# Performance work log

Measured on AMD Instinct MI355X. Metric: run time of the kernel, lower is better.

The kernel has to match this reference:

```python
import jax
import jax.numpy as jnp
from jax import lax

D_MODEL = 1024
BATCH = 8
SEQ = 2048
DEPTH = 2

N_META = 16
RMS_EPS = 1e-6
LN_EPS = 1e-5
D_A = D_MODEL // 2
D_B = D_MODEL // 2
CONV_A_WIDTH = 31
CONV_B_WIDTH = 3
EVEN_COLS = 2 * D_A + 3 * D_B
HEAD_DIM = 64
N_Q_HEADS = 8
N_KV_HEADS = 2
GQA_GROUP = N_Q_HEADS // N_KV_HEADS
D_ATT = N_Q_HEADS * HEAD_DIM
D_KV = N_KV_HEADS * HEAD_DIM
WINDOW = 128
BLOCK = 128
ROPE_THETA = 10000.0
RWKV_HEAD = 64
D_R = D_MODEL // 2
N_R_HEADS = D_R // RWKV_HEAD
LORA_W = 64
LORA_A = 64
LORA_G = 128
RWKV_GN_EPS = 64e-5
ATT_COLS = D_ATT + 2 * D_KV
RWKV_COLS = 3 * D_R + LORA_W + LORA_A + LORA_G
ODD_COLS = ATT_COLS + RWKV_COLS
D_FF = 2816
FF_CONV_WIDTH = 3
NEG_INF = -1e30


def rms_norm(x, g):
    xf = x.astype(jnp.float32)
    y = xf * lax.rsqrt(jnp.mean(xf * xf, axis=-1, keepdims=True) + RMS_EPS)
    return (y * g.astype(jnp.float32)).astype(x.dtype)


def layer_norm(x, g, b):
    xf = x.astype(jnp.float32)
    mu = jnp.mean(xf, axis=-1, keepdims=True)
    var = jnp.mean(jnp.square(xf - mu), axis=-1, keepdims=True)
    y = (xf - mu) * lax.rsqrt(var + LN_EPS)
    return (y * g.astype(jnp.float32) + b.astype(jnp.float32)).astype(x.dtype)


def causal_dwconv(x, w):
    k_width, ch = w.shape
    return lax.conv_general_dilated(
        x, w[:, None, :].astype(x.dtype), window_strides=(1,),
        padding=[(k_width - 1, 0)], dimension_numbers=('NWC', 'WIO', 'NWC'),
        feature_group_count=ch)


def rope(x, pos):
    half = x.shape[-1] // 2
    inv = ROPE_THETA ** (-jnp.arange(half, dtype=jnp.float32) / half)
    ang = pos.astype(jnp.float32)[:, None] * inv[None, :]
    cos = jnp.cos(ang)[None, :, None, :]
    sin = jnp.sin(ang)[None, :, None, :]
    xf = x.astype(jnp.float32)
    x1, x2 = xf[..., :half], xf[..., half:]
    return jnp.concatenate([x1 * cos - x2 * sin, x2 * cos + x1 * sin], axis=-1).astype(x.dtype)


def conformer_conv_group(a_val, a_gate, conv_w, ln_g, ln_b):
    u = a_val * jax.nn.sigmoid(a_gate)
    u = causal_dwconv(u, conv_w)
    return jax.nn.silu(layer_norm(u, ln_g, ln_b))


def short_conv_group(gate_b, gate_c, x_in, conv_w):
    return gate_b * causal_dwconv(gate_c * x_in, conv_w)


def even_mixer(h, w_in, conv_a, ln_a_g, ln_a_b, conv_b, w_out):
    p = h @ w_in
    a_val, a_gate, g_b, g_c, x_in = jnp.split(
        p, [D_A, 2 * D_A, 2 * D_A + D_B, 2 * D_A + 2 * D_B], axis=-1)
    y = jnp.concatenate([conformer_conv_group(a_val, a_gate, conv_a, ln_a_g, ln_a_b),
                         short_conv_group(g_b, g_c, x_in, conv_b)], axis=-1)
    return y @ w_out


def swa_sink_attention(q, k, v, sinks):
    bsz, t_len = q.shape[:2]
    pad = BLOCK - N_META
    t_pad = t_len + pad
    nb = t_pad // BLOCK
    padt = lambda z: jnp.pad(z, ((0, 0), (pad, 0), (0, 0), (0, 0)))
    qb = padt(q).reshape(bsz, nb, BLOCK, N_KV_HEADS, GQA_GROUP, HEAD_DIM)
    kb = padt(k).reshape(bsz, nb, BLOCK, N_KV_HEADS, HEAD_DIM)
    vb = padt(v).reshape(bsz, nb, BLOCK, N_KV_HEADS, HEAD_DIM)

    def band(z):
        prev = jnp.pad(z, ((0, 0), (1, 0), (0, 0), (0, 0), (0, 0)))[:, :-1]
        return jnp.concatenate([prev, z], axis=2)

    k_band, v_band = band(kb), band(vb)
    k_meta, v_meta = k[:, :N_META], v[:, :N_META]
    scale = HEAD_DIM ** -0.5
    s_band = jnp.einsum('bnqkgd,bnskd->bnkgqs', qb, k_band).astype(jnp.float32) * scale
    s_meta = jnp.einsum('bnqkgd,bmkd->bnkgqm', qb, k_meta).astype(jnp.float32) * scale

    blk0 = jnp.arange(nb)[:, None] * BLOCK
    t_pos = blk0 + jnp.arange(BLOCK)[None, :]
    s_pos = blk0 - BLOCK + jnp.arange(2 * BLOCK)[None, :]
    dist = t_pos[:, :, None] - s_pos[:, None, :]
    band_ok = (s_pos[:, None, :] >= BLOCK) & (dist >= 0) & (dist < WINDOW)
    meta_ok = (pad + jnp.arange(N_META))[None, None, :] <= t_pos[:, :, None]
    s_band = jnp.where(band_ok[None, :, None, None], s_band, NEG_INF)
    s_meta = jnp.where(meta_ok[None, :, None, None], s_meta, NEG_INF)
    s_sink = jnp.broadcast_to(
        sinks.astype(jnp.float32).reshape(1, 1, N_KV_HEADS, GQA_GROUP, 1, 1),
        s_band.shape[:-1] + (1,))
    prob = jax.nn.softmax(jnp.concatenate([s_band, s_meta, s_sink], axis=-1), axis=-1)
    p_band = prob[..., :2 * BLOCK].astype(v.dtype)
    p_meta = prob[..., 2 * BLOCK:2 * BLOCK + N_META].astype(v.dtype)
    out = (jnp.einsum('bnkgqs,bnskd->bnqkgd', p_band, v_band)
           + jnp.einsum('bnkgqm,bmkd->bnqkgd', p_meta, v_meta))
    return out.reshape(bsz, t_pad, D_ATT)[:, pad:]


def wkv7_scan(r, w, k, v, a, b):
    bsz, _, nh, n = r.shape

    def step(s, inp):
        r_t, w_t, k_t, v_t, a_t, b_t = inp
        sa = jnp.einsum('bhij,bhj->bhi', s, a_t)
        s = s * w_t[:, :, None, :] + sa[..., None] * b_t[:, :, None, :] + v_t[..., None] * k_t[:, :, None, :]
        return s, jnp.einsum('bhij,bhj->bhi', s, r_t)

    xs = tuple(jnp.moveaxis(z, 1, 0) for z in (r, w, k, v, a, b))
    s0 = jnp.zeros((bsz, nh, n, n), jnp.float32)
    _, y = lax.scan(step, s0, xs)
    return jnp.moveaxis(y, 0, 1)


def rwkv7_group(pr, mu, w0, w2, a0, a2, g2, k_k, k_a, r_k, lnx_g, lnx_b):
    f32 = jnp.float32
    bsz, t_len, _ = pr.shape
    pr = pr.astype(f32)
    prev = jnp.pad(pr, ((0, 0), (1, 0), (0, 0)))[:, :-1]
    pr = pr + (prev - pr) * mu.astype(f32)
    r, k, v, wd, ad, gd = jnp.split(
        pr, [D_R, 2 * D_R, 3 * D_R, 3 * D_R + LORA_W, 3 * D_R + LORA_W + LORA_A], axis=-1)
    w_log = -jax.nn.softplus(-(w0.astype(f32) + jnp.tanh(wd) @ w2.astype(f32))) - 0.5
    decay = jnp.exp(-jnp.exp(w_log))
    alpha = jax.nn.sigmoid(a0.astype(f32) + ad @ a2.astype(f32))
    g = jax.nn.sigmoid(gd) @ g2.astype(f32)
    heads = lambda z: z.reshape(bsz, t_len, N_R_HEADS, RWKV_HEAD)
    kk = heads(k * k_k.astype(f32))
    kk = kk / jnp.maximum(jnp.sqrt(jnp.sum(kk * kk, axis=-1, keepdims=True)), 1e-12)
    k = k * (1.0 + (alpha - 1.0) * k_a.astype(f32))
    r_h, k_h, v_h, a_h = heads(r), heads(k), heads(v), heads(alpha)
    y = wkv7_scan(r_h, heads(decay), k_h, v_h, -kk, kk * a_h)
    mean = jnp.mean(y, axis=-1, keepdims=True)
    var = jnp.mean(jnp.square(y - mean), axis=-1, keepdims=True)
    y = ((y - mean) * lax.rsqrt(var + RWKV_GN_EPS)).reshape(bsz, t_len, D_R)
    y = y * lnx_g.astype(f32) + lnx_b.astype(f32)
    bonus = jnp.sum(r_h * k_h * r_k.astype(f32), axis=-1, keepdims=True) * v_h
    y = y + bonus.reshape(bsz, t_len, D_R)
    return y * g


def odd_mixer(h, w_in, sinks, mu, w0, w2, a0, a2, g2, k_k, k_a, r_k, lnx_g, lnx_b, w_out):
    bsz, t_len, _ = h.shape
    p = h @ w_in
    q = p[..., :D_ATT].reshape(bsz, t_len, N_Q_HEADS, HEAD_DIM)
    k = p[..., D_ATT:D_ATT + D_KV].reshape(bsz, t_len, N_KV_HEADS, HEAD_DIM)
    v = p[..., D_ATT + D_KV:ATT_COLS].reshape(bsz, t_len, N_KV_HEADS, HEAD_DIM)
    pos = jnp.arange(t_len)
    y_att = swa_sink_attention(rope(q, pos), rope(k, pos), v, sinks)
    y_rwkv = rwkv7_group(p[..., ATT_COLS:], mu, w0, w2, a0, a2, g2, k_k, k_a, r_k, lnx_g, lnx_b)
    y = jnp.concatenate([y_att.astype(h.dtype), y_rwkv.astype(h.dtype)], axis=-1)
    return y @ w_out


def conv_glu(h, w_up, conv_w, conv_b, w_down):
    u = h @ w_up
    gate, val = u[..., :D_FF], u[..., D_FF:]
    gate = causal_dwconv(gate, conv_w) + conv_b.astype(h.dtype)
    return (jax.nn.silu(gate) * val) @ w_down


def setup_inputs(seed: int = 0) -> dict:
    key = jax.random.key(seed)
    ks = iter(jax.random.split(key, 32))
    f32 = jnp.float32
    nrm = lambda shape, s: jax.random.normal(next(ks), shape, f32) * s
    uni = lambda shape, lo, hi: jax.random.uniform(next(ks), shape, f32, lo, hi)
    ne = (DEPTH + 1) // 2
    no = DEPTH // 2
    return {
        'x': nrm((BATCH, SEQ, D_MODEL), 1.0),
        'meta_tokens': nrm((N_META, D_MODEL), 1.0),
        'norm_mix': 1.0 + nrm((DEPTH, D_MODEL), 0.02),
        'norm_ffn': 1.0 + nrm((DEPTH, D_MODEL), 0.02),
        'norm_final': 1.0 + nrm((D_MODEL,), 0.02),
        'ev_w_in': nrm((ne, D_MODEL, EVEN_COLS), D_MODEL ** -0.5),
        'ev_conv_a': nrm((ne, CONV_A_WIDTH, D_A), CONV_A_WIDTH ** -0.5),
        'ev_ln_a_g': 1.0 + nrm((ne, D_A), 0.02),
        'ev_ln_a_b': nrm((ne, D_A), 0.02),
        'ev_conv_b': nrm((ne, CONV_B_WIDTH, D_B), CONV_B_WIDTH ** -0.5),
        'ev_w_out': nrm((ne, D_A + D_B, D_MODEL), (D_A + D_B) ** -0.5),
        'od_w_in': nrm((no, D_MODEL, ODD_COLS), D_MODEL ** -0.5),
        'od_sinks': nrm((no, N_Q_HEADS), 0.5),
        'od_mu': uni((no, RWKV_COLS), 0.0, 1.0),
        'od_w0': uni((no, D_R), -6.0, -1.0),
        'od_w2': nrm((no, LORA_W, D_R), 0.1),
        'od_a0': nrm((no, D_R), 0.1),
        'od_a2': nrm((no, LORA_A, D_R), 0.1),
        'od_g2': nrm((no, LORA_G, D_R), LORA_G ** -0.5),
        'od_k_k': 0.85 + nrm((no, D_R), 0.02),
        'od_k_a': 1.0 + nrm((no, D_R), 0.02),
        'od_r_k': nrm((no, N_R_HEADS, RWKV_HEAD), 0.1),
        'od_lnx_g': 1.0 + nrm((no, D_R), 0.02),
        'od_lnx_b': nrm((no, D_R), 0.02),
        'od_w_out': nrm((no, D_ATT + D_R, D_MODEL), (D_ATT + D_R) ** -0.5),
        'ff_w_up': nrm((DEPTH, D_MODEL, 2 * D_FF), D_MODEL ** -0.5),
        'ff_conv': nrm((DEPTH, FF_CONV_WIDTH, D_FF), FF_CONV_WIDTH ** -0.5),
        'ff_conv_b': nrm((DEPTH, D_FF), 0.02),
        'ff_w_down': nrm((DEPTH, D_FF, D_MODEL), D_FF ** -0.5),
    }


def reference(x, meta_tokens, norm_mix, norm_ffn, norm_final,
              ev_w_in, ev_conv_a, ev_ln_a_g, ev_ln_a_b, ev_conv_b, ev_w_out,
              od_w_in, od_sinks, od_mu, od_w0, od_w2, od_a0, od_a2, od_g2,
              od_k_k, od_k_a, od_r_k, od_lnx_g, od_lnx_b, od_w_out,
              ff_w_up, ff_conv, ff_conv_b, ff_w_down):
    bsz = x.shape[0]
    meta = jnp.broadcast_to(meta_tokens[None].astype(x.dtype), (bsz, N_META, D_MODEL))
    h = jnp.concatenate([meta, x], axis=1)
    for i in range(DEPTH):
        hn = rms_norm(h, norm_mix[i])
        j = i // 2
        if i % 2 == 0:
            h = h + even_mixer(hn, ev_w_in[j], ev_conv_a[j], ev_ln_a_g[j], ev_ln_a_b[j],
                               ev_conv_b[j], ev_w_out[j])
        else:
            h = h + odd_mixer(hn, od_w_in[j], od_sinks[j], od_mu[j], od_w0[j], od_w2[j],
                              od_a0[j], od_a2[j], od_g2[j], od_k_k[j], od_k_a[j], od_r_k[j],
                              od_lnx_g[j], od_lnx_b[j], od_w_out[j])
        h = h + conv_glu(rms_norm(h, norm_ffn[i]), ff_w_up[i], ff_conv[i], ff_conv_b[i], ff_w_down[i])
    return rms_norm(h, norm_final)[:, N_META:]
```

## Files before the change

kernel.hip:

```cpp
#include <hip/hip_runtime.h>
#include <hip/hip_cooperative_groups.h>
#include <cstdio>
#include <cstdint>
namespace cg = cooperative_groups;

#ifndef MK_N_LAUNCHES
#define MK_N_LAUNCHES 1
#endif

constexpr int NB = 8, SEQ = 2048, NMETA = 16, TT = SEQ + NMETA, DM = 1024;
constexpr int MR = NB * SEQ;
constexpr int MP = MR + 256;
constexpr int DFF = 2816, FCH = 1408;
constexpr int NIN = 2560;
constexpr int PRW = 1792;

constexpr size_t EO_PART = (size_t)1 << 20, EO_HM = (size_t)89 << 20, EO_EDGE_G = EO_HM + (size_t)MP * DFF * 2, EO_EDGE_V = EO_EDGE_G + (size_t)65 * 2 * DFF * 4, EO_HALO = EO_EDGE_V + (size_t)65 * 2 * DFF * 4;
namespace pg8 {
#define PG8_LAS __attribute__((address_space(3)))
typedef unsigned short bf16_t;
typedef short bf16x8 __attribute__((ext_vector_type(8)));
typedef float f32x4 __attribute__((ext_vector_type(4)));
typedef unsigned u32x4 __attribute__((ext_vector_type(4)));
constexpr int BM = 256, BK = 64, HALF = 128, HTB = HALF * BK * 2  , STAGE_BYTES = 8 * HTB, NXCD = 8, WGM = 8;

__host__ __device__ __forceinline__ int lds_byte(int r, int c) { const int st = (r >> 4) * 2 + (c >> 5), rr = r & 15, cc = c & 31, ob = rr * 64 + cc * 2; return st * 1024 + (ob ^ (((ob >> 9) & 1) << 5)); }
__host__ __device__ __forceinline__ void stage_rc(int b, int& R, int& C) { const int st = b / 1024, sb = b % 1024, swz = sb ^ (((sb >> 9) & 1) << 5); R = (st >> 1) * 16 + swz / 64; C = (st & 1) * 32 + (swz % 64) / 2; }
__host__ __device__ __forceinline__ int perm32(int rho) { const int n = rho >> 4, i = rho & 15; return 8 * (i >> 2) + 4 * n + (i & 3); }

struct Unit { int pm, pn; };
struct Gemm { const bf16_t* A; const bf16_t* Bt; int M, N, K, lda, ldb; };

struct StaticOrder {
    int nM, nN, nwg, G, c;
    __host__ __device__ void init(int M, int N, int G_, int c_) { nM = M / BM; nN = N / BM; nwg = nM * nN; G = G_; c = c_; }
    __host__ __device__ bool next(int i, Unit& u) const {
        const long L = (long)i * G + c; if (L >= nwg) return false;
        int wgid = (int)L; { const int q = nwg / NXCD, r = nwg % NXCD, xcd = wgid % NXCD, off = wgid / NXCD; wgid = (xcd < r ? xcd * (q + 1) : r * (q + 1) + (xcd - r) * q) + off; }
        const int nig = WGM * nN, gid = wgid / nig, fm = gid * WGM, gsz = (nM - fm) < WGM ? (nM - fm) : WGM;
        u.pm = fm + ((wgid % nig) % gsz); u.pn = (wgid % nig) / gsz; return true;
    }
    __device__ __forceinline__ void a_ready(const Unit&) const {}
    __device__ __forceinline__ void done(const Unit&) const {}
};

__device__ __forceinline__ unsigned cvt_pk_bf16(float lo, float hi) { unsigned r; asm volatile("v_cvt_pk_bf16_f32 %0, %1, %2" : "=v"(r) : "v"(lo), "v"(hi)); return r; }
__device__ __forceinline__ u32x4 pack8(const f32x4 a, const f32x4 b) { u32x4 w; w.x = cvt_pk_bf16(a[0], a[1]); w.y = cvt_pk_bf16(a[2], a[3]); w.z = cvt_pk_bf16(b[0], b[1]); w.w = cvt_pk_bf16(b[2], b[3]); return w; }
__device__ __forceinline__ float sigmoidf_(float x) { return __builtin_amdgcn_rcpf(1.0f + __expf(-x)); }
__device__ __forceinline__ f32x4 sig4(const f32x4 x) { return (f32x4){sigmoidf_(x[0]), sigmoidf_(x[1]), sigmoidf_(x[2]), sigmoidf_(x[3])}; }
__device__ __forceinline__ float row_rstd(const float* part, int row) {
    const f32x4* p = (const f32x4*)(part + (size_t)row * 16); const f32x4 a = p[0], b = p[1], c = p[2], d = p[3];
    const float s = ((a[0] + a[1]) + (a[2] + a[3])) + ((b[0] + b[1]) + (b[2] + b[3])) + ((c[0] + c[1]) + (c[2] + c[3])) + ((d[0] + d[1]) + (d[2] + d[3]));
    return rsqrtf(s * (1.0f / 1024.0f) + 1e-6f);
}
__device__ __forceinline__ int tpos_of_row(int row) { return row < MR ? (NMETA + (row & (SEQ - 1))) : (row < MR + NMETA ? row - MR : 0); }

struct EpiIn0 {
    static constexpr bool PERM = true, AFTER_DRAIN = false;
    bf16_t* U; bf16_t* WC; bf16_t* GB; const float* part;
    __device__ __forceinline__ void operator()(const f32x4 (&acc)[2][2][4][2], const Unit& u, int wr, int wc, int fr, int fq) const {
        const int row0 = u.pm * BM + wr * 64 + fr;
#pragma unroll
        for (int ai = 0; ai < 2; ++ai)
#pragma unroll
            for (int m = 0; m < 4; ++m) {
                const int row = row0 + ai * HALF + m * 16; const float rs = row_rstd(part, row);
                if (u.pn < 8) {
                    bf16_t* dst = (u.pn < 4 ? U : WC) + (size_t)row * 512 + (u.pn & 3) * 128 + wc * 32 + 8 * fq;
                    const f32x4 a0 = acc[ai][0][m][0] * rs, a1 = acc[ai][0][m][1] * rs, b0 = acc[ai][1][m][0] * rs, b1 = acc[ai][1][m][1] * rs;
                    f32x4 o0, o1;
                    if (u.pn < 4) { o0 = a0 * sig4(b0); o1 = a1 * sig4(b1); } else { o0 = a0 * b0; o1 = a1 * b1; }
                    *(u32x4*)dst = pack8(o0, o1);
                } else {
#pragma unroll
                    for (int bj = 0; bj < 2; ++bj) { bf16_t* dst = GB + (size_t)row * 512 + (u.pn - 8) * 256 + bj * HALF + wc * 32 + 8 * fq;
                        *(u32x4*)dst = pack8(acc[ai][bj][m][0] * rs, acc[ai][bj][m][1] * rs); }
                }
            }
    }
};
struct EpiRes {
    static constexpr bool PERM = true, AFTER_DRAIN = false;
    const float* base; float* out; float* hmeta; bf16_t* Abuf; float* part; int mode; int in_nat, out_nat;
    __device__ __forceinline__ void operator()(const f32x4 (&acc)[2][2][4][2], const Unit& u, int wr, int wc, int fr, int fq) const {
        const size_t tb = (size_t)(u.pm * 4 + u.pn) * 65536; const int wl = ((wr * 4 + wc) * 64 + fq * 16 + fr) * 8;
#pragma unroll
        for (int ai = 0; ai < 2; ++ai)
#pragma unroll
            for (int m = 0; m < 4; ++m) {
                const int lr = wr * 64 + fr + ai * HALF + m * 16, row = u.pm * BM + lr; float ss = 0.f;
#pragma unroll
                for (int bj = 0; bj < 2; ++bj) { const int col = u.pn * BM + bj * HALF + wc * 32 + 8 * fq;
                    const size_t nat = (size_t)row * DM + col, blk = tb + (size_t)(((ai * 4 + m) * 2 + bj) * 4096) + wl;
                    const float* ip = base + (in_nat ? nat : blk); float* op = out + (out_nat ? nat : blk);
                    f32x4 h0 = *(const f32x4*)ip, h1 = *(const f32x4*)(ip + 4);
                    h0 += acc[ai][bj][m][0]; h1 += acc[ai][bj][m][1];
                    *(f32x4*)op = h0; *(f32x4*)(op + 4) = h1;
                    if (mode) { ss += (h0[0] * h0[0] + h0[1] * h0[1]) + (h0[2] * h0[2] + h0[3] * h0[3]) + (h1[0] * h1[0] + h1[1] * h1[1]) + (h1[2] * h1[2] + h1[3] * h1[3]);
                        *(u32x4*)(Abuf + (size_t)row * DM + col) = pack8(h0, h1); } }
                if (mode) { ss += __shfl_xor(ss, 16); ss += __shfl_xor(ss, 32); if (fq == 0) part[(size_t)row * 16 + u.pn * 4 + wc] = ss; }
            }
    }
};
__device__ __forceinline__ float dpp_ror1(float x) { return __builtin_bit_cast(float, __builtin_amdgcn_update_dpp(0, __builtin_bit_cast(int, x), 0x121, 0xF, 0xF, false)); }
__device__ __forceinline__ float dpp_ror2(float x) { return __builtin_bit_cast(float, __builtin_amdgcn_update_dpp(0, __builtin_bit_cast(int, x), 0x122, 0xF, 0xF, false)); }
__device__ __forceinline__ f32x4 ror1_4(const f32x4 v) { return (f32x4){dpp_ror1(v[0]), dpp_ror1(v[1]), dpp_ror1(v[2]), dpp_ror1(v[3])}; }
__device__ __forceinline__ f32x4 ror2_4(const f32x4 v) { return (f32x4){dpp_ror2(v[0]), dpp_ror2(v[1]), dpp_ror2(v[2]), dpp_ror2(v[3])}; }
__device__ __forceinline__ f32x4 silu4(const f32x4 z) { return z * sig4(z); }
struct EpiUpConv {
    static constexpr bool PERM = true, AFTER_DRAIN = false;
    unsigned char* ws; const float* cw; const float* cb;
    __device__ __forceinline__ void operator()(const f32x4 (&acc)[2][2][4][2], const Unit& u, int wr, int wc, int fr, int fq) const {
        bf16_t* HM = (bf16_t*)(ws + EO_HM); float* EDGE_G = (float*)(ws + EO_EDGE_G); float* EDGE_V = (float*)(ws + EO_EDGE_V); float* HALO = (float*)(ws + EO_HALO); const float* part = (const float*)(ws + EO_PART);
        const int c0 = u.pn * 128 + wc * 32 + 8 * fq, row0 = u.pm * BM + wr * 64 + fr;
        PG8_LAS f32x4* X = (PG8_LAS f32x4*)131072;
        if (fr >= 14) {
#pragma unroll
            for (int ai = 0; ai < 2; ++ai) { const float rs = row_rstd(part, row0 + ai * HALF + 48); const int sidx = ((((2 * ai + wr) * 2 + (fr - 14)) * 4 + wc) * 4 + fq) * 2; X[sidx] = acc[ai][0][3][0] * rs; X[sidx + 1] = acc[ai][0][3][1] * rs;
                if (ai == 1 && u.pm < 64 && wr == 1) { float* hp = HALO + ((size_t)(u.pm * 2 + (fr - 14))) * 2816 + c0; *(f32x4*)hp = acc[1][0][3][0] * rs; *(f32x4*)(hp + 4) = acc[1][0][3][1] * rs; } }
            if (u.pm == 64 && wr == 0) { const float rs = row_rstd(part, row0); float* hp = HALO + ((size_t)(64 * 2 + (fr - 14))) * 2816 + c0; *(f32x4*)hp = acc[0][0][0][0] * rs; *(f32x4*)(hp + 4) = acc[0][0][0][1] * rs; }
        }
        asm volatile("s_waitcnt lgkmcnt(0)\n\ts_barrier" ::: "memory");
        const f32x4 w0a = *(const f32x4*)(cw + c0), w0b = *(const f32x4*)(cw + c0 + 4), w1a = *(const f32x4*)(cw + 2816 + c0), w1b = *(const f32x4*)(cw + 2816 + c0 + 4),
                    w2a = *(const f32x4*)(cw + 5632 + c0), w2b = *(const f32x4*)(cw + 5632 + c0 + 4), bba = *(const f32x4*)(cb + c0), bbb = *(const f32x4*)(cb + c0 + 4);
#pragma unroll
        for (int ai = 0; ai < 2; ++ai) {
            const int sg = 2 * ai + wr;
            f32x4 x15a = (f32x4){0.f, 0.f, 0.f, 0.f}, x15b = x15a, x14a = x15a, x14b = x15a;
            if (sg > 0 && fr < 2) { const int b15 = ((((sg - 1) * 2 + 1) * 4 + wc) * 4 + fq) * 2, b14 = ((((sg - 1) * 2 + 0) * 4 + wc) * 4 + fq) * 2; x15a = X[b15]; x15b = X[b15 + 1]; x14a = X[b14]; x14b = X[b14 + 1]; }
            f32x4 q1a = x15a, q1b = x15b, q2a = x14a, q2b = x14b;
#pragma unroll
            for (int m = 0; m < 4; ++m) {
                const int row = row0 + ai * HALF + m * 16; const float rs = row_rstd(part, row);
                const f32x4 ga = acc[ai][0][m][0] * rs, gb = acc[ai][0][m][1] * rs;
                const f32x4 r1a = ror1_4(ga), r1b = ror1_4(gb), r2a = ror2_4(ga), r2b = ror2_4(gb);
                f32x4 p1a = r1a, p1b = r1b, p2a = r2a, p2b = r2b;
                if (m > 0) { if (fr < 1) { p1a = q1a; p1b = q1b; } if (fr < 2) { p2a = q2a; p2b = q2b; } }
                else { if (fr == 0) { p1a = x15a; p1b = x15b; p2a = x14a; p2b = x14b; } else if (fr == 1) { p2a = x15a; p2b = x15b; } }
                q1a = r1a; q1b = r1b; q2a = r2a; q2b = r2b;
                const f32x4 va = acc[ai][1][m][0] * rs, vb = acc[ai][1][m][1] * rs;
                if (sg == 0 && m == 0 && fr < 2) {
                    float* eg = EDGE_G + ((size_t)(u.pm * 2 + fr)) * 2816 + c0; float* ev = EDGE_V + ((size_t)(u.pm * 2 + fr)) * 2816 + c0;
                    *(f32x4*)eg = ga; *(f32x4*)(eg + 4) = gb; *(f32x4*)ev = va; *(f32x4*)(ev + 4) = vb;
                } else {
                    const f32x4 za = w0a * p2a + w1a * p1a + w2a * ga + bba, zb = w0b * p2b + w1b * p1b + w2b * gb + bbb;
                    *(u32x4*)(HM + (size_t)row * 2816 + c0) = pack8(silu4(za) * va, silu4(zb) * vb);
                }
                asm volatile("" ::: "memory");
            }
        }
    }
};
struct EpiIn1 {
    static constexpr bool PERM = true, AFTER_DRAIN = false;
    bf16_t* Q; bf16_t* KB; bf16_t* VB; bf16_t* PR; const float* part; const float* ropec; const float* ropes;
    __device__ __forceinline__ void operator()(const f32x4 (&acc)[2][2][4][2], const Unit& u, int wr, int wc, int fr, int fq) const {
        const int row0 = u.pm * BM + wr * 64 + fr;
#pragma unroll
        for (int ai = 0; ai < 2; ++ai)
#pragma unroll
            for (int m = 0; m < 4; ++m) {
                const int row = row0 + ai * HALF + m * 16; const float rs = row_rstd(part, row);
                if (u.pn >= 3) {
#pragma unroll
                    for (int bj = 0; bj < 2; ++bj) *(u32x4*)(PR + (size_t)row * PRW + (u.pn - 3) * 256 + bj * HALF + wc * 32 + 8 * fq) = pack8(acc[ai][bj][m][0] * rs, acc[ai][bj][m][1] * rs);
                } else {
                    const f32x4 a0 = acc[ai][0][m][0] * rs, a1 = acc[ai][0][m][1] * rs, b0 = acc[ai][1][m][0] * rs, b1 = acc[ai][1][m][1] * rs;
                    if (u.pn == 2 && wc >= 2) {
                        bf16_t* dst = VB + (size_t)row * 128 + (wc - 2) * 64 + 8 * fq;
                        *(u32x4*)dst = pack8(a0, a1); *(u32x4*)(dst + 32) = pack8(b0, b1);
                    } else {
                        const int t = tpos_of_row(row);
                        const f32x4 c0 = *(const f32x4*)(ropec + t * 32 + 8 * fq), c1 = *(const f32x4*)(ropec + t * 32 + 8 * fq + 4);
                        const f32x4 s0 = *(const f32x4*)(ropes + t * 32 + 8 * fq), s1 = *(const f32x4*)(ropes + t * 32 + 8 * fq + 4);
                        const f32x4 x0 = a0 * c0 - b0 * s0, x1 = a1 * c1 - b1 * s1, y0 = b0 * c0 + a0 * s0, y1 = b1 * c1 + a1 * s1;
                        bf16_t* dst = (u.pn == 2) ? KB + (size_t)row * 128 + wc * 64 + 8 * fq : Q + (size_t)row * 512 + (u.pn * 4 + wc) * 64 + 8 * fq;
                        *(u32x4*)dst = pack8(x0, x1); *(u32x4*)(dst + 32) = pack8(y0, y1);
                    }
                }
            }
    }
};

template <class Epi, class Sched, bool ALIGN_EPI = false, bool SP2 = false, int CK = 0, int CLDA = 0, int CLDB = 0>
__device__ __forceinline__ void gemm_phase(PG8_LAS unsigned char* lds, const Gemm g, const Sched& S, const Epi& E, const int tid_in) {
    int tid_ = tid_in; asm volatile("" : "+v"(tid_));
    const int tid = tid_, wid = __builtin_amdgcn_readfirstlane(tid >> 6), lane = tid & 63, wr = wid >> 2, wc = wid & 3, fr = lane & 15, fq = lane >> 4;
    const int K = CK ? CK : g.K, nt = K / BK; const int lda_ = CLDA ? CLDA : g.lda, ldb_ = CLDB ? CLDB : g.ldb;
    unsigned voffA[2], voffB[2];
#pragma unroll
    for (int i = 0; i < 2; ++i) { int R, C; stage_rc(tid * 16 + i * 8192, R, C); const int Rb = Epi::PERM ? ((R & ~31) + perm32(R & 31)) : R;
        voffA[i] = (unsigned)(R * lda_ + C) * 2u; voffB[i] = (unsigned)(Rb * ldb_ + C) * 2u; }
    const size_t kstep = (size_t)(BK * 2);
    const size_t hstepA = (size_t)HALF * lda_ * 2, hstepB = (size_t)HALF * ldb_ * 2;
    const size_t tstepA = 2 * hstepA, tstepB = 2 * hstepB;
    const unsigned ldsw = (unsigned)wid * 1024u;
    const int aoff = lds_byte(wr * 64 + fr, fq * 8), boff = lds_byte(wc * 32 + fr, fq * 8);
#define PG8_SA(b, h) (((b) * 2 + (h)) * HTB)
#define PG8_SB(b, h) ((4 + (b) * 2 + (h)) * HTB)
#define PG8_STAGE(bufoff, gbase, voff) do { _Pragma("unroll") for (int _i = 0; _i < 2; ++_i) \
        __builtin_amdgcn_global_load_lds((const unsigned*)((const char*)(gbase) + (voff)[_i]), (PG8_LAS unsigned*)(lds + (bufoff) + ldsw + _i * 8192), 16, 0, 0); } while (0)
#define PG8_LDA(dst, b, h) do { _Pragma("unroll") for (int m = 0; m < 4; ++m) _Pragma("unroll") for (int k = 0; k < 2; ++k) dst[m][k] = *(const PG8_LAS bf16x8*)(lds + PG8_SA(b, h) + aoff + m * 2048 + k * 1024); } while (0)
#define PG8_LDB(dst, b, h) do { _Pragma("unroll") for (int n = 0; n < 2; ++n) _Pragma("unroll") for (int k = 0; k < 2; ++k) dst[n][k] = *(const PG8_LAS bf16x8*)(lds + PG8_SB(b, h) + boff + n * 2048 + k * 1024); } while (0)
#define PG8_MMA(ai, bj, At, Bt) do { __builtin_amdgcn_s_setprio(1); _Pragma("unroll") for (int m = 0; m < 4; ++m) _Pragma("unroll") for (int n = 0; n < 2; ++n) _Pragma("unroll") for (int k = 0; k < 2; ++k) \
        acc[ai][bj][m][n] = __builtin_amdgcn_mfma_f32_16x16x32_bf16(Bt[n][k], At[m][k], acc[ai][bj][m][n], 0, 0, 0); __builtin_amdgcn_s_setprio(0); } while (0)
#define PG8_WAIT_V(n) asm volatile("s_waitcnt vmcnt(" #n ")" ::: "memory")
#define PG8_WAIT_L(n) asm volatile("s_waitcnt lgkmcnt(" #n ")" ::: "memory")
#define PG8_BAR __builtin_amdgcn_s_barrier()
#define PG8_SCHED __builtin_amdgcn_sched_barrier(0)
    Unit cur, nxt; int ui = 0;
    if (!S.next(0, cur)) return;
    f32x4 acc[2][2][4][2];
#pragma unroll
    for (int a = 0; a < 2; ++a)
#pragma unroll
        for (int b = 0; b < 2; ++b)
#pragma unroll
            for (int m = 0; m < 4; ++m)
#pragma unroll
                for (int n = 0; n < 2; ++n) acc[a][b][m][n] = (f32x4){0.f, 0.f, 0.f, 0.f};
    bf16x8 At[4][2], B0[2][2], B1[2][2];
    const char* cA = (const char*)g.A + (size_t)cur.pm * tstepA; const char* cB = (const char*)g.Bt + (size_t)cur.pn * tstepB;
    S.a_ready(cur);
    if constexpr (SP2) {
        PG8_STAGE(PG8_SB(0, 0), cB, voffB); PG8_STAGE(PG8_SB(0, 1), cB + hstepB, voffB); PG8_STAGE(PG8_SA(0, 0), cA, voffA); PG8_STAGE(PG8_SA(0, 1), cA + hstepA, voffA);
        if (wr == 1) PG8_BAR;
        PG8_WAIT_V(2); PG8_BAR;
        PG8_STAGE(PG8_SB(1, 0), cB + kstep, voffB); PG8_STAGE(PG8_SA(1, 0), cA + kstep, voffA); PG8_STAGE(PG8_SB(1, 1), cB + hstepB + kstep, voffB);
        PG8_WAIT_V(6); PG8_BAR;
    } else {
        PG8_STAGE(PG8_SB(0, 0), cB, voffB); PG8_STAGE(PG8_SA(0, 0), cA, voffA); PG8_STAGE(PG8_SB(0, 1), cB + hstepB, voffB); PG8_STAGE(PG8_SA(0, 1), cA + hstepA, voffA);
        if (wr == 1) PG8_BAR;
        PG8_WAIT_V(4); PG8_BAR;
        PG8_STAGE(PG8_SB(1, 0), cB + kstep, voffB); PG8_STAGE(PG8_SA(1, 0), cA + kstep, voffA); PG8_STAGE(PG8_SB(1, 1), cB + hstepB + kstep, voffB);
        PG8_WAIT_V(6); PG8_BAR;
    }
    for (;;) {
        const bool has_next = S.next(ui + 1, nxt);
        const char* nA = has_next ? (const char*)g.A + (size_t)nxt.pm * tstepA : cA; const char* nB = has_next ? (const char*)g.Bt + (size_t)nxt.pn * tstepB : cB;
        for (int t = 0; t < nt; t += 2) {
            const bool last = (t == nt - 2);
            const char* a1 = cA + (size_t)(t + 1) * kstep;
            const char* a2 = last ? nA : cA + (size_t)(t + 2) * kstep; const char* b2 = last ? nB : cB + (size_t)(t + 2) * kstep;
            const char* a3 = a2 + kstep; const char* b3 = b2 + kstep;
            if (last && has_next) S.a_ready(nxt);
            if constexpr (SP2) {
            PG8_LDB(B0, 0, 0); PG8_LDB(B1, 0, 1); PG8_SCHED; PG8_LDA(At, 0, 0); PG8_STAGE(PG8_SA(1, 1), a1 + hstepA, voffA);
            PG8_WAIT_V(8); PG8_WAIT_L(0); PG8_BAR; PG8_MMA(0, 0, At, B0); PG8_MMA(0, 1, At, B1); PG8_BAR; PG8_SCHED;
            PG8_LDA(At, 0, 1); PG8_STAGE(PG8_SB(0, 0), b2, voffB); PG8_STAGE(PG8_SB(0, 1), b2 + hstepB, voffB); PG8_STAGE(PG8_SA(0, 0), a2, voffA);
            PG8_WAIT_V(8); PG8_WAIT_L(0); PG8_BAR; PG8_MMA(1, 0, At, B0); PG8_MMA(1, 1, At, B1); PG8_BAR; PG8_SCHED;
            PG8_LDB(B0, 1, 0); PG8_LDB(B1, 1, 1); PG8_SCHED; PG8_LDA(At, 1, 0); PG8_STAGE(PG8_SA(0, 1), a2 + hstepA, voffA);
            PG8_WAIT_V(8); PG8_WAIT_L(0); PG8_BAR; PG8_MMA(0, 0, At, B0); PG8_MMA(0, 1, At, B1); PG8_BAR; PG8_SCHED;
            PG8_LDA(At, 1, 1); PG8_STAGE(PG8_SB(1, 0), b3, voffB); PG8_STAGE(PG8_SB(1, 1), b3 + hstepB, voffB); PG8_STAGE(PG8_SA(1, 0), a3, voffA);
            PG8_WAIT_V(8); PG8_WAIT_L(0); PG8_BAR; PG8_MMA(1, 0, At, B0); PG8_MMA(1, 1, At, B1); PG8_BAR; PG8_SCHED;
            } else {
            PG8_LDB(B0, 0, 0); PG8_SCHED; PG8_LDA(At, 0, 0); PG8_STAGE(PG8_SA(1, 1), a1 + hstepA, voffA);
            PG8_WAIT_L(8); PG8_BAR; PG8_WAIT_L(0); PG8_MMA(0, 0, At, B0); PG8_BAR; PG8_SCHED;
            PG8_LDB(B1, 0, 1); PG8_STAGE(PG8_SB(0, 0), b2, voffB);
            PG8_BAR; PG8_WAIT_L(0); PG8_MMA(0, 1, At, B1); PG8_BAR;
            PG8_LDA(At, 0, 1); PG8_STAGE(PG8_SA(0, 0), a2, voffA);
            PG8_BAR; PG8_WAIT_L(0); PG8_MMA(1, 0, At, B0); PG8_BAR; PG8_SCHED;
            PG8_STAGE(PG8_SB(0, 1), b2 + hstepB, voffB);
            PG8_WAIT_V(6); PG8_BAR; PG8_MMA(1, 1, At, B1); PG8_BAR;
            PG8_LDB(B0, 1, 0); PG8_SCHED; PG8_LDA(At, 1, 0); PG8_STAGE(PG8_SA(0, 1), a2 + hstepA, voffA);
            PG8_WAIT_L(8); PG8_BAR; PG8_WAIT_L(0); PG8_MMA(0, 0, At, B0); PG8_BAR; PG8_SCHED;
            PG8_LDB(B1, 1, 1); PG8_STAGE(PG8_SB(1, 0), b3, voffB);
            PG8_BAR; PG8_WAIT_L(0); PG8_MMA(0, 1, At, B1); PG8_BAR;
            PG8_LDA(At, 1, 1); PG8_STAGE(PG8_SA(1, 0), a3, voffA);
            PG8_BAR; PG8_WAIT_L(0); PG8_MMA(1, 0, At, B0); PG8_BAR; PG8_SCHED;
            PG8_STAGE(PG8_SB(1, 1), b3 + hstepB, voffB);
            PG8_WAIT_V(6); PG8_BAR; PG8_MMA(1, 1, At, B1); PG8_BAR;
            }
        }
        if constexpr (ALIGN_EPI) { if (wr == 0) PG8_BAR; }
        if constexpr (!Epi::AFTER_DRAIN) { E(acc, cur, wr, wc, fr, fq); S.done(cur); }
        if (!has_next) break;
#pragma unroll
        for (int a = 0; a < 2; ++a)
#pragma unroll
            for (int b = 0; b < 2; ++b)
#pragma unroll
                for (int m = 0; m < 4; ++m)
#pragma unroll
                    for (int n = 0; n < 2; ++n) acc[a][b][m][n] = (f32x4){0.f, 0.f, 0.f, 0.f};
        cur = nxt; cA = nA; cB = nB; ++ui;
        if constexpr (ALIGN_EPI) { if (wr == 1) PG8_BAR; }
    }
    PG8_WAIT_V(0);
    if constexpr (!ALIGN_EPI) { if (wr == 0) PG8_BAR; }
    PG8_BAR;
    if constexpr (Epi::AFTER_DRAIN) { E.fused(acc, cur, wr, wc, fr, fq, lds, wid, lane); S.done(cur); }
#undef PG8_SA
#undef PG8_SB
#undef PG8_STAGE
#undef PG8_LDA
#undef PG8_LDB
#undef PG8_MMA
#undef PG8_WAIT_V
#undef PG8_WAIT_L
#undef PG8_BAR
#undef PG8_SCHED
}
}

constexpr int NWAVES = 8, NTHR = 512;
constexpr int LDS_BYTES = 147456;
#define GAS __attribute__((address_space(1)))
#define LAS __attribute__((address_space(3)))
typedef unsigned short bf16;
typedef unsigned v4u __attribute__((ext_vector_type(4)));
typedef unsigned v2u __attribute__((ext_vector_type(2)));
typedef float f32x4 __attribute__((ext_vector_type(4)));
typedef float f32x2 __attribute__((ext_vector_type(2)));
typedef float f32x16 __attribute__((ext_vector_type(16)));
typedef short bf16x8 __attribute__((ext_vector_type(8)));
typedef short s16x4 __attribute__((ext_vector_type(4)));

constexpr size_t MiB = 1u << 20;
constexpr size_t WS_CTL = 0;
constexpr size_t WS_PART = 1 * MiB;
constexpr size_t WS_ROPE = 3 * MiB;
constexpr size_t WS_HMETA = 4 * MiB;
constexpr size_t WS_LORA = 5 * MiB;
constexpr size_t WS_W = 6 * MiB;
constexpr size_t W_IN0 = WS_W, W_OUT0 = W_IN0 + (size_t)NIN * DM * 2, W_UP0 = W_OUT0 + (size_t)DM * DM * 2, W_DN0 = W_UP0 + (size_t)2 * DFF * DM * 2,
                 W_IN1 = W_DN0 + (size_t)DM * DFF * 2, W_OUT1 = W_IN1 + (size_t)NIN * DM * 2, W_UP1 = W_OUT1 + (size_t)DM * DM * 2, W_DN1 = W_UP1 + (size_t)2 * DFF * DM * 2,
                 W_END = W_DN1 + (size_t)DM * DFF * 2;
constexpr size_t WS_A = 56 * MiB;
constexpr size_t WS_R = 89 * MiB;
static_assert(W_END <= WS_A && WS_A + (size_t)MP * DM * 2 <= WS_R, "ws map");
constexpr size_t R_U = WS_R, R_WC = R_U + (size_t)MP * 512 * 2, R_GB = R_WC + (size_t)MP * 512 * 2, R_Y0 = R_GB + (size_t)MP * 512 * 2;
constexpr size_t R_HM = WS_R, R_EDGE_G = R_HM + (size_t)MP * DFF * 2, R_EDGE_V = R_EDGE_G + (size_t)65 * 2 * DFF * 4, R_HALO = R_EDGE_V + (size_t)65 * 2 * DFF * 4, R_FFN_END = R_HALO + (size_t)65 * 2 * DFF * 4;
constexpr size_t R_Q = WS_R, R_KB = R_Q + (size_t)MP * 512 * 2, R_VB = R_KB + (size_t)MP * 128 * 2, R_PR = R_VB + (size_t)MP * 128 * 2, R_Y1 = R_PR + (size_t)MP * PRW * 2, R_L1_END = R_Y1 + (size_t)MP * DM * 2;
constexpr size_t WS_END = 256 * MiB;
constexpr size_t WS_HFIN = 184 * MiB;
static_assert(EO_PART == WS_PART && EO_HM == R_HM && EO_EDGE_G == R_EDGE_G && EO_EDGE_V == R_EDGE_V && EO_HALO == R_HALO, "epilogue offsets");
static_assert(R_FFN_END <= WS_HFIN && WS_HFIN + (size_t)MR * DM * 4 <= WS_END, "final stream buffer");
static_assert(R_FFN_END <= WS_END && R_L1_END <= WS_END && R_Y0 + (size_t)MP * DM * 2 <= WS_END, "ws map 2");

#define LDS_WAIT() asm volatile("s_waitcnt lgkmcnt(0)" ::: "memory")
__device__ __forceinline__ unsigned f2bf(float f) { unsigned u = __builtin_bit_cast(unsigned, f); return (u + 0x7fffu + ((u >> 16) & 1u)) >> 16; }
__device__ __forceinline__ unsigned pk2(float lo, float hi) { return f2bf(lo) | (f2bf(hi) << 16); }
__device__ __forceinline__ float bf2f(unsigned short v) { return __builtin_bit_cast(float, (unsigned)v << 16); }
__device__ __forceinline__ float bflo(unsigned w) { return __builtin_bit_cast(float, w << 16); }
__device__ __forceinline__ float bfhi(unsigned w) { return __builtin_bit_cast(float, w & 0xffff0000u); }
__device__ __forceinline__ float sigm(float x) { return __builtin_amdgcn_rcpf(1.0f + __expf(-x)); }
__device__ __forceinline__ float dppf(float x, int ctrl_sel) {
    const int v = __builtin_bit_cast(int, x); int r;
    if (ctrl_sel == 0) r = __builtin_amdgcn_update_dpp(v, v, 0xB1, 0xF, 0xF, false);
    else if (ctrl_sel == 1) r = __builtin_amdgcn_update_dpp(v, v, 0x4E, 0xF, 0xF, false);
    else if (ctrl_sel == 2) r = __builtin_amdgcn_update_dpp(v, v, 0x141, 0xF, 0xF, false);
    else r = __builtin_amdgcn_update_dpp(v, v, 0x140, 0xF, 0xF, false);
    return __builtin_bit_cast(float, r);
}
__device__ __forceinline__ float sum16(float x) { x += dppf(x, 0); x += dppf(x, 1); x += dppf(x, 2); x += dppf(x, 3); return x; }

__device__ __forceinline__ void sum16x2(float& x0, float& x1) {
    asm volatile("s_nop 1\n\t"
        "v_add_f32_dpp %0, %0, %0 quad_perm:[1,0,3,2] row_mask:0xf bank_mask:0xf\n\t"
        "v_add_f32_dpp %1, %1, %1 quad_perm:[1,0,3,2] row_mask:0xf bank_mask:0xf\n\t"
        "s_nop 0\n\t"
        "v_add_f32_dpp %0, %0, %0 quad_perm:[2,3,0,1] row_mask:0xf bank_mask:0xf\n\t"
        "v_add_f32_dpp %1, %1, %1 quad_perm:[2,3,0,1] row_mask:0xf bank_mask:0xf\n\t"
        "s_nop 0\n\t"
        "v_add_f32_dpp %0, %0, %0 row_half_mirror row_mask:0xf bank_mask:0xf\n\t"
        "v_add_f32_dpp %1, %1, %1 row_half_mirror row_mask:0xf bank_mask:0xf\n\t"
        "s_nop 0\n\t"
        "v_add_f32_dpp %0, %0, %0 row_mirror row_mask:0xf bank_mask:0xf\n\t"
        "v_add_f32_dpp %1, %1, %1 row_mirror row_mask:0xf bank_mask:0xf\n\t"
        "s_nop 1"
        : "+v"(x0), "+v"(x1));
}
__device__ __forceinline__ float sum32(float x) { x = sum16(x); x += __shfl_xor(x, 16); return x; }
__device__ __forceinline__ float wave_sum(float v) {
#pragma unroll
    for (int o = 1; o < 64; o <<= 1) v += __shfl_xor(v, o);
    return v;
}
__device__ __forceinline__ int row_of(int b, int t) { return t >= NMETA ? b * SEQ + (t - NMETA) : MR + t; }


#define XB_TMO      128
#define XB_XCNT(j)  (256  + 64 * (j))
#define XB_XSUB(j)  (1280 + 64 * (j))
#define XB_XGEN(j)  (2304 + 64 * (j))
#define XB_TOP      3328
#define XB_TOPGEN   3392
#define XCD_BAR_WORDS 3456
#define XB_SPIN_CAP (1u << 18)
constexpr int LDSCTL_OFF = 147328, MISC_OFF = LDSCTL_OFF;
__device__ __forceinline__ unsigned xb_ld(unsigned* p)              { return __hip_atomic_load(p, __ATOMIC_RELAXED, __HIP_MEMORY_SCOPE_AGENT); }
__device__ __forceinline__ unsigned xb_add(unsigned* p, unsigned v) { return __hip_atomic_fetch_add(p, v, __ATOMIC_RELAXED, __HIP_MEMORY_SCOPE_AGENT); }
__device__ __forceinline__ unsigned xb_xcc_id() { return (unsigned)__builtin_amdgcn_s_getreg((3 << 11) | 20) & 0xFu; }
#define XB_SPIN(cond, bar) do { unsigned _sp = 0; while (cond) { __builtin_amdgcn_s_sleep(1); \
    if ((++_sp & 255u) == 0u) { if (xb_ld(&(bar)[XB_TMO])) break; if (_sp > XB_SPIN_CAP) { atomicAdd(&(bar)[XB_TMO], 1u); break; } } } } while (0)
__device__ __forceinline__ void xcd_barrier_complete(unsigned* bar, unsigned x, unsigned& nloc, unsigned& nx) {
    const unsigned G = gridDim.x * gridDim.y * gridDim.z;
    unsigned sum, cnt, mine, sp = 0u;
    for (;;) {
        sum = 0u; cnt = 0u; mine = 0u;
#pragma unroll
        for (unsigned j = 0; j < 16; ++j) { const unsigned c = xb_ld(&bar[XB_XCNT(j)]); sum += c; cnt += (c > 0u) ? 1u : 0u; mine = (j == x) ? c : mine; }
        if (sum == G) break;
        __builtin_amdgcn_s_sleep(1);
        if ((++sp & 255u) == 0u) { if (xb_ld(&bar[XB_TMO])) break; if (sp > XB_SPIN_CAP) { atomicAdd(&bar[XB_TMO], 1u); break; } }
    }
    nloc = mine > 0u ? mine : 1u; nx = cnt > 0u ? cnt : 1u;
}
__device__ __forceinline__ void xcd_barrier(unsigned* bar, volatile LAS unsigned* st, bool t0) {
    asm volatile("s_waitcnt vmcnt(0)" ::: "memory");
    __syncthreads();
    if (t0) {
        const unsigned x = xb_xcc_id();
        __builtin_amdgcn_s_waitcnt(0);
        unsigned nloc = st[0], nx = st[1];
        if (nloc == 0u) { xcd_barrier_complete(bar, x, nloc, nx); st[0] = nloc; st[1] = nx; }
        const unsigned old = xb_add(&bar[XB_XSUB(x)], 1u);
        const unsigned gen = old / nloc;
        if (old + 1u == (gen + 1u) * nloc) {
            __builtin_amdgcn_fence(__ATOMIC_RELEASE, "agent");
            asm volatile("s_waitcnt vmcnt(0)" ::: "memory");
            const unsigned og = xb_add(&bar[XB_TOP], 1u);
            const unsigned tg = og / nx;
            if (og + 1u == (tg + 1u) * nx) xb_add(&bar[XB_TOPGEN], 1u);
            else XB_SPIN(xb_ld(&bar[XB_TOPGEN]) == tg, bar);
            __builtin_amdgcn_fence(__ATOMIC_ACQUIRE, "agent");
            xb_add(&bar[XB_XGEN(x)], 1u);
            asm volatile("s_waitcnt vmcnt(0)" ::: "memory");
        } else {
            XB_SPIN(xb_ld(&bar[XB_XGEN(x)]) == gen, bar);
            __builtin_amdgcn_fence(__ATOMIC_ACQUIRE, "agent");
            asm volatile("s_waitcnt vmcnt(0)" ::: "memory");
        }
    }
    __syncthreads();
}

struct Args { const float* in[29]; float* out; unsigned char* ws; int ph_lo, ph_hi; };
typedef const __attribute__((address_space(4))) Args CArgs;

struct Frame {
    LAS unsigned char* lds; int tid, lane, wave, G, wg;
    float* out; unsigned char* ws;
};

__device__ __forceinline__ int colmap(int kind, int d) {
    if (kind == 0) return d;
    const int tile = d >> 8, bj = (d >> 7) & 1, cc = d & 127;
    if (kind == 1) {
        if (tile < 4) return (bj ? 512 : 0) + 128 * tile + cc;
        if (tile < 8) return (bj ? 2048 : 1536) + 128 * (tile - 4) + cc;
        return 1024 + (d - 2048);
    }
    if (kind == 2) return (bj ? DFF : 0) + 128 * tile + cc;
    const int w = cc >> 5, dd = cc & 31;
    if (tile < 2) return 64 * (4 * tile + w) + 32 * bj + dd;
    if (tile == 2) return (w < 2 ? 512 + 64 * w : 640 + 64 * (w - 2)) + 32 * bj + dd;
    return d;
}
__device__ __forceinline__ void p0_transpose_item(const float* W, int K, int N, bf16* WT, const float* gvec, int kind, LAS float* scr, int item, int nblk, int lane) {
    const int kb = item / nblk, db = item % nblk, k0 = 64 * kb, d0 = 32 * db, n0 = colmap(kind, d0);
#pragma unroll 8
    for (int i = 0; i < 32; ++i) { const int kk = 2 * i + (lane >> 5); float v = W[(size_t)(k0 + kk) * N + n0 + (lane & 31)]; if (gvec) v *= gvec[k0 + kk]; scr[kk * 33 + (lane & 31)] = v; }
    LDS_WAIT(); asm volatile("" ::: "memory");
    const int c = lane & 7;
#pragma unroll
    for (int j = 0; j < 4; ++j) { const int n = (lane >> 3) + 8 * j; const LAS float* s = scr + (8 * c) * 33 + n;
        v4u o; o.x = pk2(s[0 * 33], s[1 * 33]); o.y = pk2(s[2 * 33], s[3 * 33]); o.z = pk2(s[4 * 33], s[5 * 33]); o.w = pk2(s[6 * 33], s[7 * 33]);
        *(GAS v4u*)(WT + (size_t)(d0 + n) * K + k0 + 8 * c) = o; }
    LDS_WAIT(); asm volatile("" ::: "memory");
}
__device__ __forceinline__ void p0_job(Frame& F, LAS float* scr, int gw, int NGW, int& base, const float* W, int K, int N, size_t dst, const float* g, int kind) {
    const int nblk = N / 32, nitems = (K / 64) * nblk;
    int it = gw - (base % NGW); if (it < 0) it += NGW;
    for (; it < nitems; it += NGW) p0_transpose_item(W, K, N, (bf16*)(F.ws + dst), g, kind, scr, it, nblk, F.lane);
    base += nitems;
}
__device__ __forceinline__ void p0_prologue(Frame& F, CArgs& A) {
    LAS float* scr = (LAS float*)(F.lds + F.wave * 16384);
    const int gw = F.wg * NWAVES + F.wave, NGW = F.G * NWAVES, lane = F.lane;
    unsigned char* ws = F.ws;
    const float* norm_mix = A.in[2]; const float* norm_ffn = A.in[3];
    int base = 0;
    p0_job(F, scr, gw, NGW, base, A.in[5], DM, NIN, W_IN0, norm_mix, 1);
    p0_job(F, scr, gw, NGW, base, A.in[10], DM, DM, W_OUT0, nullptr, 0);
    p0_job(F, scr, gw, NGW, base, A.in[25], DM, 2 * DFF, W_UP0, norm_ffn, 2);
    p0_job(F, scr, gw, NGW, base, A.in[28], DFF, DM, W_DN0, nullptr, 0);
    p0_job(F, scr, gw, NGW, base, A.in[11], DM, NIN, W_IN1, norm_mix + DM, 3);
    p0_job(F, scr, gw, NGW, base, A.in[24], DM, DM, W_OUT1, nullptr, 0);
    p0_job(F, scr, gw, NGW, base, A.in[25] + (size_t)DM * 2 * DFF, DM, 2 * DFF, W_UP1, norm_ffn + DM, 2);
    p0_job(F, scr, gw, NGW, base, A.in[28] + (size_t)DFF * DM, DFF, DM, W_DN1, nullptr, 0);
    p0_job(F, scr, gw, NGW, base, A.in[15], 64, 512, WS_LORA, nullptr, 0);
    p0_job(F, scr, gw, NGW, base, A.in[17], 64, 512, WS_LORA + 512 * 64 * 2, nullptr, 0);
    p0_job(F, scr, gw, NGW, base, A.in[18], 128, 512, WS_LORA + 2 * 512 * 64 * 2, nullptr, 0);
    const float* x = A.in[0]; const float* meta = A.in[1];
    bf16* A0 = (bf16*)(ws + WS_A); float* part = (float*)(ws + WS_PART); float* hmeta = (float*)(ws + WS_HMETA);
    for (int row = gw; row < MP; row += NGW) {
        float* pp = part + (size_t)row * 16;
        if (row < MR + NMETA) {
            const float* src = row < MR ? x + (size_t)row * DM : meta + (size_t)(row - MR) * DM;
            float ss = 0.f;
#pragma unroll
            for (int j = 0; j < 4; ++j) { const f32x4 v = *(const GAS f32x4*)(src + j * 256 + lane * 4); ss += (v[0] * v[0] + v[1] * v[1]) + (v[2] * v[2] + v[3] * v[3]);
                v2u o; o.x = pk2(v[0], v[1]); o.y = pk2(v[2], v[3]); *(GAS v2u*)(A0 + (size_t)row * DM + j * 256 + lane * 4) = o;
                if (row >= MR) *(GAS f32x4*)(hmeta + (size_t)(row - MR) * DM + j * 256 + lane * 4) = v; }
            ss = wave_sum(ss);
            if (lane < 16) pp[lane] = lane == 0 ? ss : 0.f;
        } else {
            if (lane < 16) pp[lane] = 0.f;
#pragma unroll
            for (int j = 0; j < 4; ++j) { float zf; asm volatile("v_mov_b32 %0, 0" : "=v"(zf)); *(GAS f32x4*)(hmeta + (size_t)(row - MR) * DM + j * 256 + lane * 4) = (f32x4){zf, zf, zf, zf}; }
        }
    }
    float* rc = (float*)(ws + WS_ROPE); float* rsn = rc + TT * 32;
    for (int i = gw * 64 + lane; i < TT * 32; i += NGW * 64) {
        const int t = i >> 5, d = i & 31;
        const float inv = exp2f(-(float)d * (13.287712379549449f / 32.0f));
        const float ang = (float)t * inv;
        const float rev = ang * 0.15915494309189535f; const float a = (rev - floorf(rev)) * 6.283185307179586f;
        rc[i] = __cosf(a); rsn[i] = __sinf(a);
    }
}

__device__ __forceinline__ void conv0_phase(Frame& F, CArgs& A) {
    const bf16* U = (const bf16*)(F.ws + R_U); const bf16* WC = (const bf16*)(F.ws + R_WC); const bf16* GB = (const bf16*)(F.ws + R_GB); bf16* Y0 = (bf16*)(F.ws + R_Y0);
    const float* conv_a = A.in[6]; const float* ln_g = A.in[7]; const float* ln_b = A.in[8]; const float* conv_b = A.in[9];
    const int half = F.tid >> 8, ht = F.tid & 255, c0 = 2 * ht;
    LAS float* tile = (LAS float*)(F.lds + half * 40960);
    LAS float* stats = (LAS float*)(F.lds + half * 40960 + 32768);
    float wa[31][2];
#pragma unroll
    for (int j = 0; j < 31; ++j) { const f32x2 w = *(const f32x2*)(conv_a + j * 512 + c0); wa[j][0] = w.x; wa[j][1] = w.y; }
    float wb[3][2];
#pragma unroll
    for (int j = 0; j < 3; ++j) { const f32x2 w = *(const f32x2*)(conv_b + j * 512 + c0); wb[j][0] = w.x; wb[j][1] = w.y; }
    const f32x2 lg = *(const f32x2*)(ln_g + c0), lb = *(const f32x2*)(ln_b + c0);
    const int NU = NB * 128 + 1;
    const int nhu = 2 * F.G;
    for (int u0 = 0; u0 < NU; u0 += nhu) {
        const int u = u0 + F.wg * 2 + half; const bool act = u < NU;
        int b = 0, t0 = 0; if (act) { if (u == NB * 128) { b = 0; t0 = 0; } else { b = u >> 7; t0 = 16 + 16 * (u & 127); } }
        if (act) {
            unsigned uin[46];
#pragma unroll
            for (int i = 0; i < 46; ++i) { const int t = t0 - 30 + i; uin[i] = t >= 0 ? *(const unsigned*)(U + (size_t)row_of(b, t) * 512 + c0) : 0u; }
#pragma unroll
            for (int o = 0; o < 16; ++o) { float a0 = 0.f, a1 = 0.f;
#pragma unroll
                for (int j = 0; j < 31; ++j) { a0 += wa[j][0] * bflo(uin[o + j]); a1 += wa[j][1] * bfhi(uin[o + j]); }
                *(LAS f32x2*)(tile + o * 512 + c0) = (f32x2){a0, a1}; }
        }
        __syncthreads();
        if (act) {
            const int tok = ht >> 4, q = ht & 15; float s = 0.f, ss = 0.f;
#pragma unroll
            for (int i = 0; i < 8; ++i) { const f32x4 v = *(const LAS f32x4*)(tile + tok * 512 + i * 64 + q * 4); s += (v[0] + v[1]) + (v[2] + v[3]); ss += (v[0] * v[0] + v[1] * v[1]) + (v[2] * v[2] + v[3] * v[3]); }
            s = sum16(s); ss = sum16(ss);
            if (q == 0) { const float mu = s * (1.f / 512.f); float var = ss * (1.f / 512.f) - mu * mu; var = var < 0.f ? 0.f : var; stats[tok * 2] = mu; stats[tok * 2 + 1] = rsqrtf(var + 1e-5f); }
        }
        __syncthreads();
        if (act) {
            unsigned win[18];
#pragma unroll
            for (int i = 0; i < 18; ++i) { const int t = t0 - 2 + i; win[i] = t >= 0 ? *(const unsigned*)(WC + (size_t)row_of(b, t) * 512 + c0) : 0u; }
#pragma unroll
            for (int o = 0; o < 16; ++o) {
                const int row = row_of(b, t0 + o);
                const f32x2 v = *(const LAS f32x2*)(tile + o * 512 + c0); const float mu = stats[o * 2], rs = stats[o * 2 + 1];
                float y0 = (v.x - mu) * rs * lg.x + lb.x, y1 = (v.y - mu) * rs * lg.y + lb.y; y0 *= sigm(y0); y1 *= sigm(y1);
                *(unsigned*)(Y0 + (size_t)row * DM + c0) = pk2(y0, y1);
                float z0 = 0.f, z1 = 0.f;
#pragma unroll
                for (int j = 0; j < 3; ++j) { z0 += wb[j][0] * bflo(win[o + j]); z1 += wb[j][1] * bfhi(win[o + j]); }
                const unsigned gbv = *(const unsigned*)(GB + (size_t)row * 512 + c0);
                *(unsigned*)(Y0 + (size_t)row * DM + 512 + c0) = pk2(z0 * bflo(gbv), z1 * bfhi(gbv));
            }
        }
        __syncthreads();
    }
}

__device__ __forceinline__ void ffn_fix_phase(Frame& F, CArgs& A, int layer) {
    bf16* HM = (bf16*)(F.ws + R_HM); const float* EG = (const float*)(F.ws + R_EDGE_G); const float* EV = (const float*)(F.ws + R_EDGE_V); const float* HL = (const float*)(F.ws + R_HALO);
    const float* cw = A.in[26] + (size_t)layer * 3 * DFF; const float* cb = A.in[27] + (size_t)layer * DFF;
    const int NIT = 65 * 2 * (DFF / 4);
    for (int it = F.wg * NTHR + F.tid; it < NIT; it += F.G * NTHR) {
        const int c = (it % (DFF / 4)) * 4, pl = it / (DFF / 4), pm = pl >> 1, lr = pl & 1;
        const f32x4 g0 = *(const f32x4*)(EG + (size_t)(pm * 2 + lr) * DFF + c), v = *(const f32x4*)(EV + (size_t)(pm * 2 + lr) * DFF + c);
        f32x4 a254 = (f32x4){0.f, 0.f, 0.f, 0.f}, a255 = a254;
        if (pm < 64) { const int src = (pm & 7) == 0 ? 64 : pm - 1; a254 = *(const f32x4*)(HL + (size_t)(src * 2 + 0) * DFF + c); a255 = *(const f32x4*)(HL + (size_t)(src * 2 + 1) * DFF + c); }
        const f32x4 g1 = lr == 0 ? a255 : *(const f32x4*)(EG + (size_t)(pm * 2) * DFF + c), g2 = lr == 0 ? a254 : a255;
        const f32x4 z = *(const f32x4*)(cw + c) * g2 + *(const f32x4*)(cw + DFF + c) * g1 + *(const f32x4*)(cw + 2 * DFF + c) * g0 + *(const f32x4*)(cb + c);
        const f32x4 o = z * (f32x4){sigm(z[0]), sigm(z[1]), sigm(z[2]), sigm(z[3])} * v;
        v2u ov; ov.x = pk2(o[0], o[1]); ov.y = pk2(o[2], o[3]);
        *(v2u*)(HM + (size_t)(pm * 256 + lr) * DFF + c) = ov;
    }
}

__device__ __forceinline__ int crow(int r, int hi) { return (r & 3) + 8 * (r >> 2) + 4 * hi; }
constexpr int ATT_KS = 72, ATT_VS = 232, ATT_K_BYTES = 224 * ATT_KS * 2;
__device__ __forceinline__ void attn_unit(Frame& F, const float* sinks, int b, int kvh, int qb) {
    const bf16* Q = (const bf16*)(F.ws + R_Q); const bf16* KB = (const bf16*)(F.ws + R_KB); const bf16* VB = (const bf16*)(F.ws + R_VB); bf16* Y1 = (bf16*)(F.ws + R_Y1);
    LAS bf16* Ks = (LAS bf16*)F.lds; LAS bf16* Vt = (LAS bf16*)(F.lds + ATT_K_BYTES);
    const int tid = F.tid, lane = F.lane, wave = F.wave, g = wave >> 1, half = wave & 1, qh = kvh * 4 + g, qi = lane & 31, hi = lane >> 5;
    const bool meta = qb < 0; const int q0 = meta ? 0 : 64 * qb;
#pragma unroll
    for (int i = 0; i < 4; ++i) {
        const int id = tid + 512 * i, key = id >> 3, ch = id & 7;
        if (key < 224) {
            int row = -1;
            if (key < 192) { const int sp = q0 - 128 + key; if (!meta && sp >= 0) row = b * SEQ + sp; }
            else if (key < 208) row = MR + (key - 192);
            v4u kv = (v4u){0u, 0u, 0u, 0u}, vv = (v4u){0u, 0u, 0u, 0u};
            if (row >= 0) { kv = *(const v4u*)(KB + (size_t)row * 128 + kvh * 64 + ch * 8); vv = *(const v4u*)(VB + (size_t)row * 128 + kvh * 64 + ch * 8); }
            *(LAS v4u*)(Ks + key * ATT_KS + ch * 8) = kv;
#pragma unroll
            for (int e = 0; e < 4; ++e) { Vt[(ch * 8 + 2 * e) * ATT_VS + key] = (bf16)(vv[e] & 0xffffu); Vt[(ch * 8 + 2 * e + 1) * ATT_VS + key] = (bf16)(vv[e] >> 16); }
        }
    }
    __syncthreads();
    int qrow; if (meta) { const int m = 32 * half + qi; qrow = MR + (m < NMETA ? m : NMETA - 1); } else qrow = b * SEQ + q0 + 32 * half + qi;
    bf16x8 qr[4];
#pragma unroll
    for (int k4 = 0; k4 < 4; ++k4) qr[k4] = *(const bf16x8*)(Q + (size_t)qrow * 512 + qh * 64 + 16 * k4 + 8 * hi);
    f32x16 sc[6];
#pragma unroll
    for (int i = 0; i < 6; ++i) {
        const int t = i < 5 ? half + i : 6;
        f32x16 a = (f32x16){0.f,0.f,0.f,0.f,0.f,0.f,0.f,0.f,0.f,0.f,0.f,0.f,0.f,0.f,0.f,0.f};
#pragma unroll
        for (int k4 = 0; k4 < 4; ++k4) { const bf16x8 kf = *(const LAS bf16x8*)(Ks + (32 * t + qi) * ATT_KS + 16 * k4 + 8 * hi); a = __builtin_amdgcn_mfma_f32_32x32x16_bf16(kf, qr[k4], a, 0, 0, 0); }
        sc[i] = a;
    }
    const float sink = sinks[qh]; float mx = sink;
    const int mq = 32 * half + qi;
#pragma unroll
    for (int i = 0; i < 6; ++i)
#pragma unroll
        for (int r = 0; r < 16; ++r) {
            const int kr = crow(r, hi); bool ok;
            if (i < 5) { const int dist = 128 - 32 * i + qi - kr; const int sp = q0 - 128 + 32 * (half + i) + kr; ok = !meta && dist >= 0 && dist < 128 && sp >= 0; }
            else ok = kr < NMETA && (!meta || kr <= mq);
            const float v = ok ? sc[i][r] * 0.125f : -1e30f; sc[i][r] = v; mx = fmaxf(mx, v);
        }
    mx = fmaxf(mx, __shfl_xor(mx, 32));
    float ls = 0.f;
#pragma unroll
    for (int i = 0; i < 6; ++i)
#pragma unroll
        for (int r = 0; r < 16; ++r) { const float p = __expf(sc[i][r] - mx); sc[i][r] = p; ls += p; }
    ls += __shfl_xor(ls, 32); ls += __expf(sink - mx);
    const float inv = 1.0f / ls;
    f32x16 o[2];
    o[0] = (f32x16){0.f,0.f,0.f,0.f,0.f,0.f,0.f,0.f,0.f,0.f,0.f,0.f,0.f,0.f,0.f,0.f}; o[1] = o[0];
#pragma unroll
    for (int i = 0; i < 6; ++i) {
        const int t = i < 5 ? half + i : 6;
#pragma unroll
        for (int s2 = 0; s2 < 2; ++s2) {
            v4u pw; pw.x = pg8::cvt_pk_bf16(sc[i][8 * s2 + 0], sc[i][8 * s2 + 1]); pw.y = pg8::cvt_pk_bf16(sc[i][8 * s2 + 2], sc[i][8 * s2 + 3]);
            pw.z = pg8::cvt_pk_bf16(sc[i][8 * s2 + 4], sc[i][8 * s2 + 5]); pw.w = pg8::cvt_pk_bf16(sc[i][8 * s2 + 6], sc[i][8 * s2 + 7]);
            const bf16x8 pa = __builtin_bit_cast(bf16x8, pw);
#pragma unroll
            for (int dt = 0; dt < 2; ++dt) {
                const LAS bf16* vp = Vt + (dt * 32 + qi) * ATT_VS + 32 * t + 16 * s2 + 4 * hi;
                const v2u lo = *(const LAS v2u*)vp, hh = *(const LAS v2u*)(vp + 8);
                const v4u vw = (v4u){lo.x, lo.y, hh.x, hh.y};
                o[dt] = __builtin_amdgcn_mfma_f32_32x32x16_bf16(pa, __builtin_bit_cast(bf16x8, vw), o[dt], 0, 0, 0);
            }
        }
    }
#pragma unroll
    for (int r = 0; r < 16; ++r) {
        const int qq = crow(r, hi); const float iv = __shfl(inv, qq);
        int orow; bool ok = true;
        if (meta) { const int m = 32 * half + qq; ok = m < NMETA; orow = MR + m; } else orow = b * SEQ + q0 + 32 * half + qq;
        if (ok) {
            Y1[(size_t)orow * DM + qh * 64 + qi] = (bf16)f2bf(o[0][r] * iv);
            Y1[(size_t)orow * DM + qh * 64 + 32 + qi] = (bf16)f2bf(o[1][r] * iv);
        }
    }
    __syncthreads();
}

constexpr int IMG_PT = 0, IMG_BK = 4096, IMG_VT = 8192, IMG_QT = 10240, IMG_W16 = 11264, IMG_BYTES = 11520;
constexpr int NBLK = 129, NBLK_H1 = 65;
constexpr size_t WS_IMG = 203 * MiB;
constexpr size_t WS_G = WS_A, WS_RK = WS_A + 17 * MiB, WS_ZS = WS_A + 18 * MiB;
static_assert(WS_IMG >= R_L1_END && WS_IMG + (size_t)64 * NBLK_H1 * IMG_BYTES <= WS_END, "image region");
constexpr int P_PRL = 0, P_FW = 0, P_FK = 4096, P_FA = 8192, P_XR = 15616, P_XK = P_XR + 4096, P_FB = P_XK, P_XV = P_XK + 4096, P_WC = P_XV,
              P_TW = P_XV + 4096, P_XA = P_TW + 2304, P_SG = P_XA + 2304, P_E1 = P_TW, P_E2 = P_E1 + 4608, P_LW = P_TW + 9216, P_LA = P_LW + 4096, P_LG = P_LA + 4096,
              P_ATF = P_LW, P_RTF = P_LA, P_M = P_LG + 4096, P_T = P_M + 4224, P_PTF = P_T + 1088, P_QF = P_PTF + 4096, P_IMG = P_QF + 1088, P_SLOT = P_IMG + IMG_BYTES;
static_assert(2 * P_SLOT + 1792 <= 147328 && (P_SLOT % 16) == 0 && (P_IMG % 16) == 0 && (P_E1 % 16) == 0 && (P_E2 % 16) == 0 && P_SG + 4352 <= P_LW && P_E2 + 4608 <= P_LW, "prep lds map");
constexpr int PRS = 456;
__device__ __forceinline__ float wsum64(float x) { x = sum16(x); x += __shfl_xor(x, 16); x += __shfl_xor(x, 32); return x; }

__device__ __forceinline__ void rwkv_prep_phase(Frame& F, CArgs& A, int nbase, int cnt) {
    const bf16* PR = (const bf16*)(F.ws + R_PR);
    const bf16* w2t = (const bf16*)(F.ws + WS_LORA); const bf16* a2t = w2t + 512 * 64; const bf16* g2t = a2t + 512 * 64;
    const int tid = F.tid, lane = F.lane, wave = F.wave;
    const int nunits = 64 * cnt;
    if (F.wg >= nunits) return;
    int ld_pr[2], ld_pc[2]; bool ld_ok[2];
#pragma unroll
    for (int i = 0; i < 2; ++i) { const int q = tid + 512 * i; ld_ok[i] = q < 952; ld_pr[i] = ld_ok[i] ? q / 56 : 0; ld_pc[i] = ld_ok[i] ? q % 56 : 0; }
#define PP_LOAD(id_, dst) do { const int idc_ = (id_) < nunits ? (id_) : F.wg; const int ch_ = idc_ & 63, n_ = nbase + (idc_ >> 6), b_ = ch_ >> 3, h_ = ch_ & 7; \
        _Pragma("unroll") for (int i_ = 0; i_ < 2; ++i_) { const int pr = ld_pr[i_], pc = ld_pc[i_]; \
            const int col = pc < 8 ? 64 * h_ + 8 * pc : pc < 16 ? 512 + 64 * h_ + 8 * (pc - 8) : pc < 24 ? 1024 + 64 * h_ + 8 * (pc - 16) : 1536 + 8 * (pc - 24); \
            int gr = n_ == 0 ? MR + pr - 1 : n_ == 1 ? (pr == 0 ? MR + NMETA - 1 : b_ * SEQ + pr - 1) : b_ * SEQ + 16 * (n_ - 1) - 1 + pr; \
            const bool zero_ = (n_ == 0 && pr == 0); if (zero_) gr = MR; \
            v4u v_ = *(const v4u*)(PR + (size_t)gr * PRW + col); if (zero_) v_ = (v4u){0u, 0u, 0u, 0u}; dst[i_] = v_; } } while (0)
    v4u pf0[2], pf1[2];
    PP_LOAD(F.wg, pf0); PP_LOAD(F.wg + F.G, pf1);
    int cur_chain = -1;
    LAS float* MU = (LAS float*)(F.lds + 2 * P_SLOT);
    bf16x8 c_bfr[4]; f32x2 c_w0 = (f32x2){0.f, 0.f}, c_a0 = c_w0, c_kk = c_w0, c_ka = c_w0, c_rk = c_w0;
#pragma unroll
    for (int i = 0; i < 4; ++i) c_bfr[i] = (bf16x8){0, 0, 0, 0, 0, 0, 0, 0};
    const int tid_base = tid;
#pragma unroll 1
    for (int id0 = F.wg; id0 < nunits; id0 += 2 * F.G) {
    int tid = tid_base; asm volatile("" : "+v"(tid));
    const int lane = tid & 63, wave = __builtin_amdgcn_readfirstlane(tid >> 6);
    const int tt = tid >> 5, jp = tid & 31, j0 = 2 * jp;
    const int chain = id0 & 63, b = chain >> 3, h = chain & 7, ch0 = 64 * h + j0;
    const bool act1 = id0 + F.G < nunits;
    if (chain != cur_chain) {
        cur_chain = chain;
        const float* mu = A.in[13];
        if (tid < 448) { const int c = tid; const int gcol = c < 64 ? 64 * h + c : c < 128 ? 512 + 64 * h + (c - 64) : c < 192 ? 1024 + 64 * h + (c - 128) : 1536 + (c - 192); MU[c] = mu[gcol]; }
        { const int nb = wave & 3, grp = wave >> 2, ar = lane & 15, ak = 8 * (lane >> 4);
          if (grp == 0) { c_bfr[0] = *(const bf16x8*)(w2t + (size_t)(64 * h + 16 * nb + ar) * 64 + ak); c_bfr[1] = *(const bf16x8*)(w2t + (size_t)(64 * h + 16 * nb + ar) * 64 + 32 + ak);
                          c_bfr[2] = *(const bf16x8*)(a2t + (size_t)(64 * h + 16 * nb + ar) * 64 + ak); c_bfr[3] = *(const bf16x8*)(a2t + (size_t)(64 * h + 16 * nb + ar) * 64 + 32 + ak); }
          else {
#pragma unroll
              for (int k = 0; k < 4; ++k) c_bfr[k] = *(const bf16x8*)(g2t + (size_t)(64 * h + 16 * nb + ar) * 128 + 32 * k + ak); } }
        c_w0 = *(const f32x2*)(A.in[14] + ch0); c_a0 = *(const f32x2*)(A.in[16] + ch0); c_kk = *(const f32x2*)(A.in[19] + ch0); c_ka = *(const f32x2*)(A.in[20] + ch0); c_rk = *(const f32x2*)(A.in[21] + ch0);
    }
#define PP_SLOTS(...) do { _Pragma("unroll") for (int sl = 0; sl < 2; ++sl) { if (sl == 0 || act1) { \
        LAS unsigned char* L = F.lds + sl * P_SLOT; const int n = nbase + ((id0 + sl * F.G) >> 6); const int r0 = n == 0 ? MR : b * SEQ + 16 * (n - 1); (void)L; (void)n; (void)r0; \
        __VA_ARGS__ } } } while (0)
#pragma unroll
    for (int i = 0; i < 2; ++i) if (ld_ok[i]) { *(LAS v4u*)((LAS bf16*)(F.lds + P_PRL) + ld_pr[i] * PRS + 8 * ld_pc[i]) = pf0[i]; *(LAS v4u*)((LAS bf16*)(F.lds + P_SLOT + P_PRL) + ld_pr[i] * PRS + 8 * ld_pc[i]) = pf1[i]; }
    PP_LOAD(id0 + 2 * F.G, pf0); PP_LOAD(id0 + 3 * F.G, pf1);
    __syncthreads();
    PP_SLOTS({
        LAS bf16* PRL = (LAS bf16*)(L + P_PRL); LAS float* XR = (LAS float*)(L + P_XR); LAS float* XK = (LAS float*)(L + P_XK); LAS float* XV = (LAS float*)(L + P_XV);
        LAS bf16* TW = (LAS bf16*)(L + P_TW); LAS bf16* XA = (LAS bf16*)(L + P_XA); LAS bf16* SG = (LAS bf16*)(L + P_SG);
        const int t2 = tid >> 5, l32 = tid & 31;
        _Pragma("unroll") for (int i = 0; i < 14; ++i) {
            const int c = l32 + 32 * i;
            const float cur = bf2f(PRL[(1 + t2) * PRS + c]), prv = bf2f(PRL[t2 * PRS + c]);
            const float x = cur + (prv - cur) * MU[c];
            if (c < 64) XR[t2 * 64 + c] = x; else if (c < 128) XK[t2 * 64 + c - 64] = x; else if (c < 192) XV[t2 * 64 + c - 128] = x;
            else if (c < 256) { const float e = __expf(2.0f * x); TW[t2 * 72 + c - 192] = (bf16)f2bf(1.0f - 2.0f * __builtin_amdgcn_rcpf(e + 1.0f)); }
            else if (c < 320) XA[t2 * 72 + c - 256] = (bf16)f2bf(x); else SG[t2 * 136 + c - 320] = (bf16)f2bf(sigm(x));
        }
    });
    __syncthreads();
    PP_SLOTS({
        LAS bf16* TW = (LAS bf16*)(L + P_TW); LAS bf16* XA = (LAS bf16*)(L + P_XA); LAS bf16* SG = (LAS bf16*)(L + P_SG);
        LAS float* LW = (LAS float*)(L + P_LW); LAS float* LA = (LAS float*)(L + P_LA); LAS float* LG = (LAS float*)(L + P_LG);
        const int nb = wave & 3, grp = wave >> 2, ar = lane & 15, ak = 8 * (lane >> 4);
        pg8::f32x4 d0 = (pg8::f32x4){0.f, 0.f, 0.f, 0.f}, d1 = d0;
        if (grp == 0) {
            _Pragma("unroll") for (int k = 0; k < 2; ++k) { const bf16x8 af = *(const LAS bf16x8*)(TW + ar * 72 + 32 * k + ak); d0 = __builtin_amdgcn_mfma_f32_16x16x32_bf16(af, c_bfr[k], d0, 0, 0, 0); }
            _Pragma("unroll") for (int k = 0; k < 2; ++k) { const bf16x8 af = *(const LAS bf16x8*)(XA + ar * 72 + 32 * k + ak); d1 = __builtin_amdgcn_mfma_f32_16x16x32_bf16(af, c_bfr[2 + k], d1, 0, 0, 0); }
            _Pragma("unroll") for (int r = 0; r < 4; ++r) { LW[(4 * (lane >> 4) + r) * 64 + 16 * nb + ar] = d0[r]; LA[(4 * (lane >> 4) + r) * 64 + 16 * nb + ar] = d1[r]; }
        } else {
            _Pragma("unroll") for (int k = 0; k < 4; ++k) { const bf16x8 af = *(const LAS bf16x8*)(SG + ar * 136 + 32 * k + ak); d0 = __builtin_amdgcn_mfma_f32_16x16x32_bf16(af, c_bfr[k], d0, 0, 0, 0); }
            _Pragma("unroll") for (int r = 0; r < 4; ++r) LG[(4 * (lane >> 4) + r) * 64 + 16 * nb + ar] = d0[r];
        }
    });
    __syncthreads();
    PP_SLOTS({
        LAS float* XR = (LAS float*)(L + P_XR); LAS float* XK = (LAS float*)(L + P_XK); LAS float* XV = (LAS float*)(L + P_XV);
        LAS float* LW = (LAS float*)(L + P_LW); LAS float* LA = (LAS float*)(L + P_LA); LAS float* LG = (LAS float*)(L + P_LG);
        LAS float* FW = (LAS float*)(L + P_FW); LAS float* FK = (LAS float*)(L + P_FK); LAS float* FA = (LAS float*)(L + P_FA); LAS float* FB = (LAS float*)(L + P_FB);
        LAS bf16* I_VT = (LAS bf16*)(L + P_IMG + IMG_VT);
        const f32x2 lw = *(const LAS f32x2*)(LW + tt * 64 + j0), la = *(const LAS f32x2*)(LA + tt * 64 + j0), lg = *(const LAS f32x2*)(LG + tt * 64 + j0);
        const f32x2 xr = *(const LAS f32x2*)(XR + tt * 64 + j0), xk = *(const LAS f32x2*)(XK + tt * 64 + j0), xv = *(const LAS f32x2*)(XV + tt * 64 + j0);
        const float wd0 = __expf(-0.6065306597126334f * sigm(c_w0.x + lw.x)), wd1 = __expf(-0.6065306597126334f * sigm(c_w0.y + lw.y));
        const float al0 = sigm(c_a0.x + la.x), al1 = sigm(c_a0.y + la.y);
        const float q0 = xk.x * c_kk.x, q1 = xk.y * c_kk.y;
        const float nrm = sum32(q0 * q0 + q1 * q1); const float rn = 1.0f / fmaxf(sqrtf(nrm), 1e-12f);
        const float kk0 = q0 * rn, kk1 = q1 * rn;
        const float kn0 = xk.x * (1.0f + (al0 - 1.0f) * c_ka.x), kn1 = xk.y * (1.0f + (al1 - 1.0f) * c_ka.y);
        const float rkp = sum32(xr.x * kn0 * c_rk.x + xr.y * kn1 * c_rk.y);
        asm volatile("" ::: "memory");
        *(LAS f32x2*)(FW + tt * 64 + j0) = (f32x2){wd0, wd1}; *(LAS f32x2*)(FK + tt * 64 + j0) = (f32x2){kn0, kn1};
        *(LAS f32x2*)(FA + tt * 64 + j0) = (f32x2){-kk0, -kk1}; *(LAS f32x2*)(FB + tt * 64 + j0) = (f32x2){kk0 * al0, kk1 * al1};
        I_VT[j0 * 16 + tt] = (bf16)f2bf(xv.x); I_VT[(j0 + 1) * 16 + tt] = (bf16)f2bf(xv.y);
        if (n > 0 || b == 0) {
            *(unsigned*)((bf16*)(F.ws + WS_G) + (size_t)(r0 + tt) * 512 + ch0) = pk2(lg.x, lg.y);
            if (jp == 0) ((float*)(F.ws + WS_RK))[(size_t)(r0 + tt) * 8 + h] = rkp;
        }
    });
    __syncthreads();
    if (tid < 128) { const int sl = tid >> 6, j = tid & 63; if (sl == 0 || act1) { LAS float* FW = (LAS float*)(F.lds + sl * P_SLOT + P_FW); LAS float* WC = (LAS float*)(F.lds + sl * P_SLOT + P_WC); float wc = 1.0f;
#pragma unroll
        for (int s = 0; s < 16; ++s) { wc *= FW[s * 64 + j]; WC[s * 64 + j] = wc; } } }
    __syncthreads();
    PP_SLOTS({
        LAS float* XR = (LAS float*)(L + P_XR); LAS float* FK = (LAS float*)(L + P_FK); LAS float* FA = (LAS float*)(L + P_FA); LAS float* FB = (LAS float*)(L + P_FB);
        LAS float* WC = (LAS float*)(L + P_WC); LAS bf16* E1 = (LAS bf16*)(L + P_E1); LAS bf16* E2 = (LAS bf16*)(L + P_E2); LAS float* ATF = (LAS float*)(L + P_ATF); LAS float* RTF = (LAS float*)(L + P_RTF);
        LAS bf16* I_BK = (LAS bf16*)(L + P_IMG + IMG_BK); LAS float* I_W16 = (LAS float*)(L + P_IMG + IMG_W16);
        const int s = tt;
        _Pragma("unroll") for (int e = 0; e < 2; ++e) { const int j = j0 + e;
            const float wp = s > 0 ? WC[(s - 1) * 64 + j] : 1.0f, wcv = WC[s * 64 + j], w16 = WC[15 * 64 + j], iw = 1.0f / wcv;
            const float at = wp * FA[s * 64 + j], rt = wcv * XR[s * 64 + j], bh = FB[s * 64 + j] * iw, kh = FK[s * 64 + j] * iw;
            E1[s * 72 + j] = (bf16)f2bf(bh); E1[(16 + s) * 72 + j] = (bf16)f2bf(kh); E2[s * 72 + j] = (bf16)f2bf(at); E2[(16 + s) * 72 + j] = (bf16)f2bf(rt);
            ATF[s * 64 + j] = at; RTF[s * 64 + j] = rt;
            I_BK[j * 32 + s] = (bf16)f2bf(bh * w16); I_BK[j * 32 + 16 + s] = (bf16)f2bf(kh * w16);
            if (s == 0) { const int jt = j >> 5, jj = j & 31, hi_ = (jj >> 2) & 1, r_ = (jj & 3) + 4 * (jj >> 3); I_W16[hi_ * 32 + jt * 16 + r_] = w16; }
        }
    });
    __syncthreads();
    if (wave < 2 && (wave == 0 || act1)) {
        LAS unsigned char* L = F.lds + wave * P_SLOT; LAS bf16* E1 = (LAS bf16*)(L + P_E1); LAS bf16* E2 = (LAS bf16*)(L + P_E2); LAS float* M = (LAS float*)(L + P_M);
        const int m = lane & 31, hh = lane >> 5;
        f32x16 d = (f32x16){0.f,0.f,0.f,0.f,0.f,0.f,0.f,0.f,0.f,0.f,0.f,0.f,0.f,0.f,0.f,0.f};
#pragma unroll
        for (int ks = 0; ks < 4; ++ks) { const bf16x8 af = *(const LAS bf16x8*)(E1 + m * 72 + 16 * ks + 8 * hh), bfv = *(const LAS bf16x8*)(E2 + m * 72 + 16 * ks + 8 * hh); d = __builtin_amdgcn_mfma_f32_32x32x16_bf16(af, bfv, d, 0, 0, 0); }
#pragma unroll
        for (int r = 0; r < 16; ++r) { const int mr = crow(r, hh), nc = m; const int u = mr & 15, s = nc & 15; const bool keep = (nc < 16) ? (u < s) : (u <= s);
            M[mr * 33 + nc] = keep ? d[r] : 0.0f; }
    }
    __syncthreads();
    if ((tid & 63) < 16 && tid < 128 && (tid < 64 || act1)) { const int sl = tid >> 6, rr = tid & 15; LAS float* M = (LAS float*)(F.lds + sl * P_SLOT + P_M); LAS float* T = (LAS float*)(F.lds + sl * P_SLOT + P_T); float t[16];
#pragma unroll
        for (int s = 0; s < 16; ++s) { float acc = (rr == s) ? 1.0f : 0.0f;
#pragma unroll
            for (int u = 0; u < s; ++u) acc += t[u] * M[u * 33 + s];
            t[s] = acc; }
#pragma unroll
        for (int s = 0; s < 16; ++s) T[rr * 17 + s] = t[s]; }
    __syncthreads();
    PP_SLOTS({
        LAS float* ATF = (LAS float*)(L + P_ATF); LAS float* M = (LAS float*)(L + P_M); LAS float* T = (LAS float*)(L + P_T); LAS float* PTF = (LAS float*)(L + P_PTF); LAS float* QF = (LAS float*)(L + P_QF);
        LAS bf16* I_PT = (LAS bf16*)(L + P_IMG + IMG_PT); LAS bf16* I_QT = (LAS bf16*)(L + P_IMG + IMG_QT);
        const int s = tt; float p0 = 0.f, p1 = 0.f;
        _Pragma("unroll") for (int u = 0; u < 16; ++u) { const float tv = T[u * 17 + s]; const f32x2 av = *(const LAS f32x2*)(ATF + u * 64 + j0); p0 += tv * av.x; p1 += tv * av.y; }
        *(LAS f32x2*)(PTF + s * 64 + j0) = (f32x2){p0, p1}; *(LAS unsigned*)(I_PT + s * 64 + j0) = pk2(p0, p1);
        if (tid < 256) { const int u = tid >> 4, sq = tid & 15; float q = 0.f;
            _Pragma("unroll") for (int x = 0; x < 16; ++x) q += M[(16 + u) * 33 + x] * T[x * 17 + sq];
            QF[u * 17 + sq] = q; I_QT[sq * 16 + u] = (bf16)f2bf(q); }
    });
    __syncthreads();
    PP_SLOTS({
        LAS float* RTF = (LAS float*)(L + P_RTF); LAS float* M = (LAS float*)(L + P_M); LAS float* PTF = (LAS float*)(L + P_PTF); LAS float* QF = (LAS float*)(L + P_QF);
        LAS bf16* I_PT = (LAS bf16*)(L + P_IMG + IMG_PT); LAS bf16* I_QT = (LAS bf16*)(L + P_IMG + IMG_QT);
        const int s = tt; const f32x2 rv = *(const LAS f32x2*)(RTF + s * 64 + j0); float p0 = rv.x, p1 = rv.y;
        _Pragma("unroll") for (int u = 0; u < 16; ++u) { const float mv = M[u * 33 + 16 + s]; const f32x2 pv = *(const LAS f32x2*)(PTF + u * 64 + j0); p0 += mv * pv.x; p1 += mv * pv.y; }
        *(LAS unsigned*)(I_PT + (16 + s) * 64 + j0) = pk2(p0, p1);
        if (tid < 256) { const int u = tid >> 4, sq = tid & 15; float q = M[(16 + u) * 33 + 16 + sq];
            _Pragma("unroll") for (int x = 0; x < 16; ++x) q += QF[u * 17 + x] * M[x * 33 + 16 + sq];
            I_QT[(16 + sq) * 16 + u] = (bf16)f2bf(q); }
    });
    __syncthreads();
    PP_SLOTS({
        const int nl = n - nbase;
        unsigned char* dst = F.ws + WS_IMG + ((size_t)chain * NBLK_H1 + nl) * IMG_BYTES;
        for (int q = tid; q < IMG_BYTES / 16; q += NTHR) *(v4u*)(dst + q * 16) = *(const LAS v4u*)(L + P_IMG + q * 16);
    });
    asm volatile("s_waitcnt lgkmcnt(0)\n\ts_barrier" ::: "memory");
    }
#undef PP_LOAD
#undef PP_SLOTS
}

constexpr int SL_PT = 0, SL_BK = 4352, SL_VT = SL_BK + 5120, SL_QT = SL_VT + 3072, SL_W16 = SL_QT + 1536, SL_BUF = SL_W16 + 256;
constexpr int SL_YL = 2 * SL_BUF, SL_END = SL_YL + 2 * 4096;
static_assert((SL_BUF % 16) == 0 && SL_END <= 131072, "scan lds map");

__device__ __forceinline__ void rwkv_scan(Frame& F, CArgs& A, int chain, int nlo, int nhi) {
    const int b = chain >> 3, h = chain & 7;
    const int tid = F.tid, lane = F.lane, wave = F.wave;
    LAS unsigned char* L = F.lds;
    const unsigned char* img0 = F.ws + WS_IMG + (size_t)chain * NBLK_H1 * IMG_BYTES;
    const int cnt = nhi - nlo;
#define S3_BAR() asm volatile("s_waitcnt lgkmcnt(0)\n\ts_barrier" ::: "memory")
    if (wave >= 2) {
        bf16* Y1 = (bf16*)(F.ws + R_Y1);
        const int ht = tid - 128;
        int lsrc[2], ldst[2]; bool lok[2];
#pragma unroll
        for (int i = 0; i < 2; ++i) { const int q = ht + 384 * i; lok[i] = q < IMG_BYTES / 16; lsrc[i] = lok[i] ? q * 16 : 0; int d;
            if (q < 256) d = SL_PT + (q >> 3) * 136 + (q & 7) * 16;
            else if (q < 512) d = SL_BK + ((q - 256) >> 2) * 80 + ((q - 256) & 3) * 16;
            else if (q < 640) d = SL_VT + ((q - 512) >> 1) * 48 + ((q - 512) & 1) * 16;
            else if (q < 704) d = SL_QT + ((q - 640) >> 1) * 48 + ((q - 640) & 1) * 16;
            else d = SL_W16 + (q - 704) * 16;
            ldst[i] = d; }
        const bool pw = wave < 6; const int pt = 4 * ((wave - 2) & 3) + (lane >> 4), pc = 4 * (lane & 15);
        const f32x4 c_lg = *(const f32x4*)(A.in[22] + 64 * h + pc), c_lb = *(const f32x4*)(A.in[23] + 64 * h + pc);
        const bf16* Gp = (const bf16*)(F.ws + WS_G) + 64 * h + pc; const float* RKp = (const float*)(F.ws + WS_RK) + h;
#define S3_LOAD(m, pf) do { const int mm_ = (m) < cnt ? (m) : cnt - 1; const unsigned char* ip_ = img0 + (size_t)mm_ * IMG_BYTES; pf[0] = *(const v4u*)(ip_ + lsrc[0]); pf[1] = *(const v4u*)(ip_ + lsrc[1]); } while (0)
#define S3_LAND(buf, pf) do { *(LAS v4u*)(L + (buf) * SL_BUF + ldst[0]) = pf[0]; if (lok[1]) *(LAS v4u*)(L + (buf) * SL_BUF + ldst[1]) = pf[1]; } while (0)
#define S3_PLOAD(m, gg, xv, rk) do { const int mm_ = (m) < cnt ? (m) : cnt - 1; const int nn_ = nlo + mm_; const size_t r0_ = nn_ == 0 ? (size_t)MR : (size_t)(b * SEQ + 16 * (nn_ - 1)); \
        const unsigned char* vt_ = img0 + (size_t)mm_ * IMG_BYTES + IMG_VT + pc * 32 + pt * 2; \
        gg = *(const v2u*)(Gp + (r0_ + pt) * 512); rk = RKp[(r0_ + pt) * 8]; \
        xv[0] = bf2f(*(const bf16*)(vt_)); xv[1] = bf2f(*(const bf16*)(vt_ + 32)); xv[2] = bf2f(*(const bf16*)(vt_ + 64)); xv[3] = bf2f(*(const bf16*)(vt_ + 96)); } while (0)
#define S3_HELP(m, pfN, ggC, xvC, rkC) do { \
        const int cb = (m) & 1; \
        if ((m) + 1 < cnt) S3_LAND(cb ^ 1, pfN); \
        S3_LOAD((m) + 3, pfN); \
        S3_BAR(); \
        if (pw) { const f32x4 y = *(const LAS f32x4*)(L + SL_YL + cb * 4096 + (pt * 64 + pc) * 4); \
          const int nn_ = nlo + (m); const int r0 = nn_ == 0 ? MR : b * SEQ + 16 * (nn_ - 1); \
          const float mean = sum16((y[0] + y[1]) + (y[2] + y[3])) * (1.0f / 64.0f); const f32x4 d = y - mean; \
          const float var = sum16((d[0] * d[0] + d[1] * d[1]) + (d[2] * d[2] + d[3] * d[3])) * (1.0f / 64.0f); const float rs = rsqrtf(var + 64e-5f); \
          const float g0 = bflo(ggC.x), g1 = bfhi(ggC.x), g2 = bflo(ggC.y), g3 = bfhi(ggC.y); \
          const float o0 = (d[0] * rs * c_lg[0] + c_lb[0] + rkC * xvC[0]) * g0, o1 = (d[1] * rs * c_lg[1] + c_lb[1] + rkC * xvC[1]) * g1, \
                      o2 = (d[2] * rs * c_lg[2] + c_lb[2] + rkC * xvC[2]) * g2, o3 = (d[3] * rs * c_lg[3] + c_lb[3] + rkC * xvC[3]) * g3; \
          if (nn_ > 0 || b == 0) { v2u ov; ov.x = pk2(o0, o1); ov.y = pk2(o2, o3); *(v2u*)(Y1 + (size_t)(r0 + pt) * DM + 512 + 64 * h + pc) = ov; } } \
        S3_PLOAD((m) + 2, ggC, xvC, rkC); \
    } while (0)
        v4u pfA[2], pfB[2]; v2u ggA, ggB; float xvA[4], xvB[4], rkA, rkB;
        S3_LOAD(0, pfA); S3_LAND(0, pfA); S3_LOAD(1, pfB); S3_LOAD(2, pfA);
        S3_PLOAD(0, ggA, xvA, rkA); S3_PLOAD(1, ggB, xvB, rkB);
        S3_BAR();
#pragma unroll 1
        for (int m = 0; m < cnt; m += 2) {
            S3_HELP(m, pfB, ggA, xvA, rkA);
            if (m + 1 < cnt) S3_HELP(m + 1, pfA, ggB, xvB, rkB);
        }
#undef S3_LOAD
#undef S3_LAND
#undef S3_PLOAD
#undef S3_HELP
    } else {
        const int it = wave, qi = lane & 31, hi = lane >> 5;
        f32x16 z0 = (f32x16){0.f,0.f,0.f,0.f,0.f,0.f,0.f,0.f,0.f,0.f,0.f,0.f,0.f,0.f,0.f,0.f}, z1 = z0;
        float* zs = (float*)(F.ws + WS_ZS) + ((size_t)(chain * 2 + it) * 2 * 64 + lane) * 16;
        if (nlo > 0) { z0 = *(const f32x16*)zs; z1 = *(const f32x16*)(zs + 64 * 16); }
        S3_BAR();
#define S3_PK(dst, zz, o) do { dst.x = pg8::cvt_pk_bf16(zz[o + 0], zz[o + 1]); dst.y = pg8::cvt_pk_bf16(zz[o + 2], zz[o + 3]); dst.z = pg8::cvt_pk_bf16(zz[o + 4], zz[o + 5]); dst.w = pg8::cvt_pk_bf16(zz[o + 6], zz[o + 7]); } while (0)
#pragma unroll 1
        for (int m = 0; m < cnt; ++m) {
            const int cb = m & 1;
            const LAS unsigned char* B_ = L + cb * SL_BUF;
            const bf16x8 vfr = *(const LAS bf16x8*)(B_ + SL_VT + (32 * it + qi) * 48 + hi * 16);
            const bf16x8 qf = *(const LAS bf16x8*)(B_ + SL_QT + qi * 48 + hi * 16);
            v4u aw[4];
#pragma unroll
            for (int ks = 0; ks < 4; ++ks) {
                const LAS unsigned char* pp = B_ + SL_PT + qi * 136 + (16 * ks + 4 * hi) * 2;
                const v2u lo = *(const LAS v2u*)pp, hh = *(const LAS v2u*)(pp + 16); aw[ks] = (v4u){lo.x, lo.y, hh.x, hh.y}; }
            v4u bw[2]; bf16x8 kf[2]; f32x4 wv[2][4];
            const LAS float* w16 = (const LAS float*)(B_ + SL_W16) + hi * 32;
#pragma unroll
            for (int jt = 0; jt < 2; ++jt) { const LAS unsigned char* bp = B_ + SL_BK + (32 * jt + qi) * 80;
                const v2u lo = *(const LAS v2u*)(bp + 8 * hi), hh = *(const LAS v2u*)(bp + 16 + 8 * hi); bw[jt] = (v4u){lo.x, lo.y, hh.x, hh.y};
                kf[jt] = *(const LAS bf16x8*)(bp + 32 + 16 * hi);
#pragma unroll
                for (int r4 = 0; r4 < 4; ++r4) wv[jt][r4] = *(const LAS f32x4*)(w16 + jt * 16 + 4 * r4); }
            __builtin_amdgcn_sched_barrier(0);
            v4u zb[4]; S3_PK(zb[0], z0, 0); S3_PK(zb[1], z0, 8); S3_PK(zb[2], z1, 0); S3_PK(zb[3], z1, 8);
            f32x16 acc = (f32x16){0.f,0.f,0.f,0.f,0.f,0.f,0.f,0.f,0.f,0.f,0.f,0.f,0.f,0.f,0.f,0.f};
            acc = __builtin_amdgcn_mfma_f32_32x32x16_bf16(qf, vfr, acc, 0, 0, 0);
#pragma unroll
            for (int ks = 0; ks < 4; ++ks) acc = __builtin_amdgcn_mfma_f32_32x32x16_bf16(__builtin_bit_cast(bf16x8, aw[ks]), __builtin_bit_cast(bf16x8, zb[ks]), acc, 0, 0, 0);
            f32x16 zn0, zn1;
#pragma unroll
            for (int r4 = 0; r4 < 4; ++r4)
#pragma unroll
                for (int e = 0; e < 4; ++e) { zn0[4 * r4 + e] = z0[4 * r4 + e] * wv[0][r4][e]; zn1[4 * r4 + e] = z1[4 * r4 + e] * wv[1][r4][e]; }
            { LAS float* YL = (LAS float*)(L + SL_YL + cb * 4096);
#pragma unroll
              for (int r = 8; r < 16; ++r) YL[(crow(r, hi) - 16) * 64 + 32 * it + qi] = acc[r]; }
            v4u sab; S3_PK(sab, acc, 0);
            zn0 = __builtin_amdgcn_mfma_f32_32x32x16_bf16(kf[0], vfr, zn0, 0, 0, 0);
            zn1 = __builtin_amdgcn_mfma_f32_32x32x16_bf16(kf[1], vfr, zn1, 0, 0, 0);
            zn0 = __builtin_amdgcn_mfma_f32_32x32x16_bf16(__builtin_bit_cast(bf16x8, bw[0]), __builtin_bit_cast(bf16x8, sab), zn0, 0, 0, 0);
            zn1 = __builtin_amdgcn_mfma_f32_32x32x16_bf16(__builtin_bit_cast(bf16x8, bw[1]), __builtin_bit_cast(bf16x8, sab), zn1, 0, 0, 0);
            z0 = zn0; z1 = zn1;
            S3_BAR();
        }
        if (nhi < NBLK) { *(f32x16*)zs = z0; *(f32x16*)(zs + 64 * 16) = z1; }
#undef S3_PK
    }
#undef S3_BAR
    __syncthreads();
}

__device__ __forceinline__ void final_phase(Frame& F, CArgs& A) {
    const float* part = (const float*)(F.ws + WS_PART); const float* gf = A.in[4]; float* out = F.out; const float* hin = (const float*)(F.ws + WS_HFIN);
    const int gw = F.wg * NWAVES + F.wave, NGW = F.G * NWAVES, lane = F.lane;
    f32x4 gv[4];
#pragma unroll
    for (int j = 0; j < 4; ++j) gv[j] = *(const f32x4*)(gf + j * 256 + lane * 4);
    for (int row = gw; row < MR; row += NGW) {
        const float rs = pg8::row_rstd(part, row);
#pragma unroll
        for (int j = 0; j < 4; ++j) { const size_t o = (size_t)row * DM + j * 256 + lane * 4; *(f32x4*)(out + o) = *(const f32x4*)(hin + o) * rs * gv[j]; }
    }
}

__device__ __forceinline__ void meta_res_gemm(Frame& F, const bf16* Aop, int lda, const bf16* Bop, int ldb, int K, float* hmeta, bf16* Abuf, float* part, int mode, int g) {
    const int lane = F.lane, wave = F.wave, nb = wave & 3, kh = wave >> 2, kq = 8 * (lane >> 4), r16 = lane & 15;
    const int khalf = K / 2, k0 = kh * khalf, nks = khalf / 32;
    const bf16* ap = Aop + (size_t)(MR + r16) * lda + k0 + kq;
    const bf16* bp = Bop + (size_t)(64 * g + 16 * nb + r16) * ldb + k0 + kq;
    pg8::f32x4 d = (pg8::f32x4){0.f, 0.f, 0.f, 0.f};
#pragma unroll 4
    for (int k = 0; k < nks; ++k) { const bf16x8 af = *(const bf16x8*)(ap + 32 * k); const bf16x8 bfv = *(const bf16x8*)(bp + 32 * k); d = __builtin_amdgcn_mfma_f32_16x16x32_bf16(af, bfv, d, 0, 0, 0); }
    LAS float* red = (LAS float*)F.lds;
    if (kh == 1) *(LAS pg8::f32x4*)(red + (nb * 64 + lane) * 4) = d;
    __syncthreads();
    if (kh == 0) {
        const pg8::f32x4 o = *(const LAS pg8::f32x4*)(red + (nb * 64 + lane) * 4); d += o;
        const int col = 64 * g + 16 * nb + r16;
#pragma unroll
        for (int r = 0; r < 4; ++r) { const int row = 4 * (lane >> 4) + r; float h = hmeta[(size_t)row * DM + col] + d[r]; hmeta[(size_t)row * DM + col] = h; d[r] = h;
            if (mode) Abuf[(size_t)(MR + row) * DM + col] = (bf16)f2bf(h); }
    }
    __syncthreads();
    if (mode) {
        if (kh == 0) {
#pragma unroll
            for (int r = 0; r < 4; ++r) { const float ss = sum16(d[r] * d[r]); if (r16 == 0) red[(4 * (lane >> 4) + r) * 4 + nb] = ss; }
        }
        __syncthreads();
        if (F.tid < 16) { const pg8::f32x4 v = *(const LAS pg8::f32x4*)(red + F.tid * 4); part[(size_t)(MR + F.tid) * 16 + g] = (v[0] + v[1]) + (v[2] + v[3]); }
        __syncthreads();
    }
}

#ifdef NO_ATTN
#define ATTN_UNIT(b, k, q) do { } while (0)
#else
#define ATTN_UNIT(b, k, q) attn_unit(F, A.in[12], (b), (k), (q))
#endif
constexpr int N_PHASES = 17;
#ifndef RES_SP2
#define RES_SP2 true
#endif
#ifndef DBGLAST
#define DBGLAST 6
#endif
#ifndef DBG15
#define DBG15 3
#endif
#ifndef DBG_NPH
#define DBG_NPH 18
#endif
__global__ void __launch_bounds__(NTHR, 2) hyb_fwd(Args args) {
    extern __shared__ __attribute__((aligned(16))) unsigned char lds[];
    const int lo = args.ph_lo, hi = args.ph_hi;
#if MK_N_LAUNCHES == 1
    {
        for (int u = threadIdx.x; u < (LDS_BYTES - LDSCTL_OFF) / 4; u += NTHR) ((LAS unsigned*)((LAS unsigned char*)lds + LDSCTL_OFF))[u] = 0u;
        __syncthreads();
        if (threadIdx.x == 0) (void)xb_add(&((unsigned*)(args.ws + WS_CTL))[1024 + XB_XCNT(xb_xcc_id())], 1u);
    }
#endif
    const int wave_s = __builtin_amdgcn_readfirstlane(threadIdx.x >> 6);
#ifndef PROBE_MASK
#define PROBE_MASK 0u
#endif
#pragma unroll 1
    for (int pq = 2 * lo; pq < 2 * hi; ++pq) {
        const int p = pq >> 1; if ((pq & 1) && !((PROBE_MASK >> p) & 1u)) continue;
#define PHF() CArgs* ap_ = (CArgs*)__builtin_amdgcn_kernarg_segment_ptr(); asm volatile("" : "+s"(ap_)); CArgs& A = *ap_; \
        unsigned z_; asm volatile("s_mov_b32 %0, 0" : "=s"(z_)); \
        Frame F; F.tid = (wave_s << 6) | (int)__builtin_amdgcn_mbcnt_hi(~0u, __builtin_amdgcn_mbcnt_lo(~0u, z_)); asm volatile("" : "+v"(F.tid)); \
        F.lds = (LAS unsigned char*)lds; F.lane = F.tid & 63; F.wave = __builtin_amdgcn_readfirstlane(F.tid >> 6); F.G = gridDim.x; F.wg = blockIdx.x; F.out = A.out; F.ws = A.ws; \
        unsigned char* ws = A.ws; float* part = (float*)(ws + WS_PART); float* hmeta = (float*)(ws + WS_HMETA); pg8::bf16_t* Abuf = (pg8::bf16_t*)(ws + WS_A); (void)part; (void)hmeta; (void)Abuf
        int kind, layer = 0, ch = 0, sub = 2;
        switch (p) {
            case 0: kind = 0; break; case 1: kind = 1; break; case 2: kind = 2; break; case 3: kind = 3; sub = 0; break;
            case 4: kind = 4; break; case 5: kind = 5; break; case 6: kind = 3; break;
            case 7: kind = 6; break; case 8: kind = 7; break; case 9: kind = 9; break; case 10: kind = 7; ch = 1; break; case 11: kind = 9; ch = 1; break;
            case 12: kind = 3; sub = 1; break;
            case 13: kind = 4; layer = 1; break; case 14: kind = 5; layer = 1; break; case 15: kind = 3; layer = 1; break;
            default: kind = 8; break;
        }
        if (kind == 0) { PHF(); p0_prologue(F, A); }
        else if (kind == 1) { PHF(); pg8::Gemm g{Abuf, (const pg8::bf16_t*)(ws + W_IN0), MP, NIN, DM, DM, DM}; pg8::StaticOrder S; S.init(MP, NIN, F.G, F.wg);
            pg8::EpiIn0 E{(pg8::bf16_t*)(ws + R_U), (pg8::bf16_t*)(ws + R_WC), (pg8::bf16_t*)(ws + R_GB), part};
            pg8::gemm_phase<pg8::EpiIn0, pg8::StaticOrder, true, true, DM, DM, DM>(F.lds, g, S, E, F.tid); }
        else if (kind == 2) { PHF(); conv0_phase(F, A); }
        else if (kind == 3) { PHF();
            const bool o0 = (sub == 0), o1 = (sub == 1), od = (sub == 2);
            const pg8::bf16_t* Aop = (const pg8::bf16_t*)(ws + (o0 ? R_Y0 : o1 ? R_Y1 : R_HM));
            const pg8::bf16_t* Bop = (const pg8::bf16_t*)(ws + (o0 ? W_OUT0 : o1 ? W_OUT1 : (layer ? W_DN1 : W_DN0)));
            const int Kd = od ? DFF : DM, ldbd = od ? DFF : DM;
            const float* base = o0 ? A.in[0] : (const float*)A.out;
            const pg8::Gemm g{Aop, Bop, MP, DM, Kd, Kd, ldbd};
            pg8::StaticOrder S; S.init(MR, DM, F.G, F.wg);
            const bool lastres = od && layer == 1;
            pg8::EpiRes E{base, lastres ? (float*)(ws + WS_HFIN) : (float*)A.out, hmeta, Abuf, part, 1, o0 ? 1 : 0, lastres ? 1 : 0};
            if (od) pg8::gemm_phase<pg8::EpiRes, pg8::StaticOrder, true, RES_SP2, DFF, DFF, DFF>(F.lds, g, S, E, F.tid);
            else pg8::gemm_phase<pg8::EpiRes, pg8::StaticOrder, true, RES_SP2, DM, DM, DM>(F.lds, g, S, E, F.tid);
            if (blockIdx.x < 16 && !(pq & 1)) {
                CArgs* am_ = (CArgs*)__builtin_amdgcn_kernarg_segment_ptr(); asm volatile("" : "+s"(am_)); unsigned char* wsm = am_->ws;
                unsigned zm_; asm volatile("s_mov_b32 %0, 0" : "=s"(zm_));
                Frame Fm; Fm.tid = (wave_s << 6) | (int)__builtin_amdgcn_mbcnt_hi(~0u, __builtin_amdgcn_mbcnt_lo(~0u, zm_)); asm volatile("" : "+v"(Fm.tid));
                Fm.lds = (LAS unsigned char*)lds; Fm.lane = Fm.tid & 63; Fm.wave = __builtin_amdgcn_readfirstlane(Fm.tid >> 6); Fm.G = gridDim.x; Fm.wg = blockIdx.x; Fm.out = nullptr; Fm.ws = wsm;
                const bf16* Am = (const bf16*)(wsm + (o0 ? R_Y0 : o1 ? R_Y1 : R_HM));
                const bf16* Bm = (const bf16*)(wsm + (o0 ? W_OUT0 : o1 ? W_OUT1 : (layer ? W_DN1 : W_DN0)));
                meta_res_gemm(Fm, Am, od ? DFF : DM, Bm, od ? DFF : DM, od ? DFF : DM, (float*)(wsm + WS_HMETA), (bf16*)(wsm + WS_A), (float*)(wsm + WS_PART), 1, (int)blockIdx.x);
            } }
        else if (kind == 4) { PHF(); pg8::Gemm g{Abuf, (const pg8::bf16_t*)(ws + (layer ? W_UP1 : W_UP0)), MP, 2 * DFF, DM, DM, DM}; pg8::StaticOrder S; S.init(MP, 2 * DFF, F.G, F.wg);
            pg8::EpiUpConv E{ws, A.in[26] + (size_t)layer * 3 * DFF, A.in[27] + (size_t)layer * DFF};
            pg8::gemm_phase<pg8::EpiUpConv, pg8::StaticOrder, true, true, DM, DM, DM>(F.lds, g, S, E, F.tid); }
        else if (kind == 5) { PHF(); ffn_fix_phase(F, A, layer); }
        else if (kind == 6) { PHF(); pg8::Gemm g{Abuf, (const pg8::bf16_t*)(ws + W_IN1), MP, NIN, DM, DM, DM}; pg8::StaticOrder S; S.init(MP, NIN, F.G, F.wg);
            pg8::EpiIn1 E{(pg8::bf16_t*)(ws + R_Q), (pg8::bf16_t*)(ws + R_KB), (pg8::bf16_t*)(ws + R_VB), (pg8::bf16_t*)(ws + R_PR), part, (const float*)(ws + WS_ROPE), (const float*)(ws + WS_ROPE) + TT * 32};
            pg8::gemm_phase<pg8::EpiIn1, pg8::StaticOrder, true, true, DM, DM, DM>(F.lds, g, S, E, F.tid); }
        else if (kind == 7) { PHF();
            const int cnt = ch == 0 ? NBLK_H1 : NBLK - NBLK_H1, nbase = ch == 0 ? 0 : NBLK_H1;
            rwkv_prep_phase(F, A, nbase, cnt);
        }
        else if (kind == 9) { PHF();
            const int NCH = 64;
            if (F.G > NCH && F.wg < NCH) rwkv_scan(F, A, F.wg, ch == 0 ? 0 : NBLK_H1, ch == 0 ? NBLK_H1 : NBLK);
            else {
                if (F.G <= NCH) for (int c = F.wg; c < NCH; c += F.G) rwkv_scan(F, A, c, ch == 0 ? 0 : NBLK_H1, ch == 0 ? NBLK_H1 : NBLK);
                if (ch == 0) { const int NAW = F.G > NCH ? F.G - NCH : F.G, aw = F.G > NCH ? F.wg - NCH : F.wg;
                    for (int id = aw; id < 514; id += NAW) { if (id < 512) ATTN_UNIT(id >> 6, (id >> 5) & 1, id & 31); else ATTN_UNIT(0, id - 512, -1); } }
            }
        }
        else if (kind == 8) { PHF(); final_phase(F, A); }
#if MK_N_LAUNCHES == 1
        if (pq + 1 < 2 * hi) {
            if (hi > 1000) cg::this_grid().sync();
            CArgs* ab_ = (CArgs*)__builtin_amdgcn_kernarg_segment_ptr(); asm volatile("" : "+s"(ab_));
            unsigned zb_; asm volatile("s_mov_b32 %0, 0" : "=s"(zb_));
            const bool t0 = (wave_s == 0) && (__builtin_amdgcn_mbcnt_hi(~0u, __builtin_amdgcn_mbcnt_lo(~0u, zb_)) == 0u);
            xcd_barrier((unsigned*)(ab_->ws + WS_CTL) + 1024, (volatile LAS unsigned*)((LAS unsigned char*)lds + MISC_OFF) + 8, t0);
        }
#endif
    }
}

extern "C" void kernel_launch(void* const* d_in, const int* in_sizes, int n_in, void* d_out, int out_size, void* d_ws, size_t ws_size, hipStream_t stream) {
    static int grid = 0;
    if (grid == 0) {
        if (n_in != 29 || out_size != MR * DM || ws_size < WS_END) { fprintf(stderr, "kernel_launch: unexpected shapes (n_in %d out %d ws %zu)\n", n_in, out_size, ws_size); grid = -1; return; }
        int dev = 0, cus = 0, per_cu = 0;
        if (hipGetDevice(&dev) != hipSuccess || hipDeviceGetAttribute(&cus, hipDeviceAttributeMultiprocessorCount, dev) != hipSuccess) { grid = -1; return; }
        if (hipFuncSetAttribute((const void*)hyb_fwd, hipFuncAttributeMaxDynamicSharedMemorySize, LDS_BYTES) != hipSuccess) { fprintf(stderr, "kernel_launch: hipFuncSetAttribute failed\n"); grid = -1; return; }
        if (hipOccupancyMaxActiveBlocksPerMultiprocessor(&per_cu, (const void*)hyb_fwd, NTHR, LDS_BYTES) != hipSuccess || per_cu < 1) { fprintf(stderr, "kernel_launch: occupancy query says %d\n", per_cu); per_cu = 1; }
        (void)hipGetLastError();
        grid = cus;
    }
    if (grid < 0) return;
    Args a{};
    for (int i = 0; i < 29; ++i) a.in[i] = (const float*)d_in[i];
    a.out = (float*)d_out; a.ws = (unsigned char*)d_ws;
#if MK_N_LAUNCHES == 1
    if (hipMemsetAsync((char*)d_ws + WS_CTL, 0, 65536, stream) != hipSuccess) { fprintf(stderr, "kernel_launch: memset failed\n"); return; }
    a.ph_lo = 0; a.ph_hi = N_PHASES;
    void* kargs[] = {&a};
    hipError_t e = hipLaunchCooperativeKernel((const void*)hyb_fwd, dim3(grid), dim3(NTHR), kargs, LDS_BYTES, stream);
    if (e != hipSuccess) fprintf(stderr, "cooperative launch failed: %s (grid %d)\n", hipGetErrorString(e), grid);
#else
    for (int p = 0; p < N_PHASES; ++p) { a.ph_lo = p; a.ph_hi = p + 1; hipLaunchKernelGGL(hyb_fwd, dim3(grid), dim3(NTHR), LDS_BYTES, stream, a); }
#endif
}
```

Baseline: 1.580 ms.

## Vectorize RWKV prep LDS passes, pad layouts, and triple-buffer scan pipeline

Rewrites the RWKV prep phase to use paired/vectorized LDS loads and stores, hoists register preloads ahead of dependent arithmetic, and replaces __syncthreads with a lighter lgkmcnt wait plus barrier. It also pads the M, T and BK LDS tile strides to reduce bank conflicts. The scan stage moves from double to triple buffering with a deeper prefetch distance and reads the V tile from LDS instead of global memory. The cost is more LDS and registers for the extra buffers, plus a gather step when the padded image is written back out. An inactive barrier-timing probe is added behind a macro.

Result: faster. 1.438 ms (-9.0%).

```diff
diff --git a/kernel.hip b/kernel.hip
--- a/kernel.hip
+++ b/kernel.hip
@@ -690,8 +690,10 @@
 static_assert(WS_IMG >= R_L1_END && WS_IMG + (size_t)64 * NBLK_H1 * IMG_BYTES <= WS_END, "image region");
 constexpr int P_PRL = 0, P_FW = 0, P_FK = 4096, P_FA = 8192, P_XR = 15616, P_XK = P_XR + 4096, P_FB = P_XK, P_XV = P_XK + 4096, P_WC = P_XV,
               P_TW = P_XV + 4096, P_XA = P_TW + 2304, P_SG = P_XA + 2304, P_E1 = P_TW, P_E2 = P_E1 + 4608, P_LW = P_TW + 9216, P_LA = P_LW + 4096, P_LG = P_LA + 4096,
-              P_ATF = P_LW, P_RTF = P_LA, P_M = P_LG + 4096, P_T = P_M + 4224, P_PTF = P_T + 1088, P_QF = P_PTF + 4096, P_IMG = P_QF + 1088, P_SLOT = P_IMG + IMG_BYTES;
-static_assert(2 * P_SLOT + 1792 <= 147328 && (P_SLOT % 16) == 0 && (P_IMG % 16) == 0 && (P_E1 % 16) == 0 && (P_E2 % 16) == 0 && P_SG + 4352 <= P_LW && P_E2 + 4608 <= P_LW, "prep lds map");
+              P_ATF = P_LW, P_RTF = P_LA, P_M = P_LG + 4096, P_T = P_M + 4608, P_PTF = P_T + 1280, P_QF = P_PTF + 4096, P_IMG = P_QF + 1088,
+              PI_PT = 0, PI_BK = 4096, PI_VT = PI_BK + 4608, PI_QT = PI_VT + 2048, PI_W16 = PI_QT + 1024, PI_BYTES = PI_W16 + 256, P_SLOT = P_IMG + PI_BYTES;
+constexpr int MS = 36, TS = 20, BKS = 36;
+static_assert(2 * P_SLOT + 1792 <= 147328 && (P_SLOT % 16) == 0 && (P_IMG % 16) == 0 && (P_E1 % 16) == 0 && (P_E2 % 16) == 0 && P_SG + 4352 <= P_LW && P_E2 + 4608 <= P_LW && (P_T % 16) == 0 && (P_M % 16) == 0, "prep lds map");
 constexpr int PRS = 456;
 __device__ __forceinline__ float wsum64(float x) { x = sum16(x); x += __shfl_xor(x, 16); x += __shfl_xor(x, 32); return x; }
 
@@ -704,6 +706,7 @@
     int ld_pr[2], ld_pc[2]; bool ld_ok[2];
 #pragma unroll
     for (int i = 0; i < 2; ++i) { const int q = tid + 512 * i; ld_ok[i] = q < 952; ld_pr[i] = ld_ok[i] ? q / 56 : 0; ld_pc[i] = ld_ok[i] ? q % 56 : 0; }
+#define PP_BAR() asm volatile("s_waitcnt lgkmcnt(0)\n\ts_barrier" ::: "memory")
 #define PP_LOAD(id_, dst) do { const int idc_ = (id_) < nunits ? (id_) : F.wg; const int ch_ = idc_ & 63, n_ = nbase + (idc_ >> 6), b_ = ch_ >> 3, h_ = ch_ & 7; \
         _Pragma("unroll") for (int i_ = 0; i_ < 2; ++i_) { const int pr = ld_pr[i_], pc = ld_pc[i_]; \
             const int col = pc < 8 ? 64 * h_ + 8 * pc : pc < 16 ? 512 + 64 * h_ + 8 * (pc - 8) : pc < 24 ? 1024 + 64 * h_ + 8 * (pc - 16) : 1536 + 8 * (pc - 24); \
@@ -743,21 +746,24 @@
 #pragma unroll
     for (int i = 0; i < 2; ++i) if (ld_ok[i]) { *(LAS v4u*)((LAS bf16*)(F.lds + P_PRL) + ld_pr[i] * PRS + 8 * ld_pc[i]) = pf0[i]; *(LAS v4u*)((LAS bf16*)(F.lds + P_SLOT + P_PRL) + ld_pr[i] * PRS + 8 * ld_pc[i]) = pf1[i]; }
     PP_LOAD(id0 + 2 * F.G, pf0); PP_LOAD(id0 + 3 * F.G, pf1);
-    __syncthreads();
+    PP_BAR();
     PP_SLOTS({
         LAS bf16* PRL = (LAS bf16*)(L + P_PRL); LAS float* XR = (LAS float*)(L + P_XR); LAS float* XK = (LAS float*)(L + P_XK); LAS float* XV = (LAS float*)(L + P_XV);
         LAS bf16* TW = (LAS bf16*)(L + P_TW); LAS bf16* XA = (LAS bf16*)(L + P_XA); LAS bf16* SG = (LAS bf16*)(L + P_SG);
         const int t2 = tid >> 5, l32 = tid & 31;
-        _Pragma("unroll") for (int i = 0; i < 14; ++i) {
-            const int c = l32 + 32 * i;
-            const float cur = bf2f(PRL[(1 + t2) * PRS + c]), prv = bf2f(PRL[t2 * PRS + c]);
-            const float x = cur + (prv - cur) * MU[c];
-            if (c < 64) XR[t2 * 64 + c] = x; else if (c < 128) XK[t2 * 64 + c - 64] = x; else if (c < 192) XV[t2 * 64 + c - 128] = x;
-            else if (c < 256) { const float e = __expf(2.0f * x); TW[t2 * 72 + c - 192] = (bf16)f2bf(1.0f - 2.0f * __builtin_amdgcn_rcpf(e + 1.0f)); }
-            else if (c < 320) XA[t2 * 72 + c - 256] = (bf16)f2bf(x); else SG[t2 * 136 + c - 320] = (bf16)f2bf(sigm(x));
+        _Pragma("unroll") for (int i = 0; i < 7; ++i) {
+            const int c = 2 * l32 + 64 * i;
+            const unsigned cu = *(const LAS unsigned*)(PRL + (1 + t2) * PRS + c), pv = *(const LAS unsigned*)(PRL + t2 * PRS + c); const f32x2 m2 = *(const LAS f32x2*)(MU + c);
+            const float c0_ = bflo(cu), c1_ = bfhi(cu); const float x0 = c0_ + (bflo(pv) - c0_) * m2.x, x1 = c1_ + (bfhi(pv) - c1_) * m2.y;
+            if (i == 0) *(LAS f32x2*)(XR + t2 * 64 + 2 * l32) = (f32x2){x0, x1};
+            else if (i == 1) *(LAS f32x2*)(XK + t2 * 64 + 2 * l32) = (f32x2){x0, x1};
+            else if (i == 2) *(LAS f32x2*)(XV + t2 * 64 + 2 * l32) = (f32x2){x0, x1};
+            else if (i == 3) { const float e0 = __expf(2.0f * x0), e1 = __expf(2.0f * x1); *(LAS unsigned*)(TW + t2 * 72 + 2 * l32) = pk2(1.0f - 2.0f * __builtin_amdgcn_rcpf(e0 + 1.0f), 1.0f - 2.0f * __builtin_amdgcn_rcpf(e1 + 1.0f)); }
+            else if (i == 4) *(LAS unsigned*)(XA + t2 * 72 + 2 * l32) = pk2(x0, x1);
+            else *(LAS unsigned*)(SG + t2 * 136 + 64 * (i - 5) + 2 * l32) = pk2(sigm(x0), sigm(x1));
         }
     });
-    __syncthreads();
+    PP_BAR();
     PP_SLOTS({
         LAS bf16* TW = (LAS bf16*)(L + P_TW); LAS bf16* XA = (LAS bf16*)(L + P_XA); LAS bf16* SG = (LAS bf16*)(L + P_SG);
         LAS float* LW = (LAS float*)(L + P_LW); LAS float* LA = (LAS float*)(L + P_LA); LAS float* LG = (LAS float*)(L + P_LG);
@@ -772,12 +778,12 @@
             _Pragma("unroll") for (int r = 0; r < 4; ++r) LG[(4 * (lane >> 4) + r) * 64 + 16 * nb + ar] = d0[r];
         }
     });
-    __syncthreads();
+    PP_BAR();
     PP_SLOTS({
         LAS float* XR = (LAS float*)(L + P_XR); LAS float* XK = (LAS float*)(L + P_XK); LAS float* XV = (LAS float*)(L + P_XV);
         LAS float* LW = (LAS float*)(L + P_LW); LAS float* LA = (LAS float*)(L + P_LA); LAS float* LG = (LAS float*)(L + P_LG);
         LAS float* FW = (LAS float*)(L + P_FW); LAS float* FK = (LAS float*)(L + P_FK); LAS float* FA = (LAS float*)(L + P_FA); LAS float* FB = (LAS float*)(L + P_FB);
-        LAS bf16* I_VT = (LAS bf16*)(L + P_IMG + IMG_VT);
+        LAS bf16* I_VT = (LAS bf16*)(L + P_IMG + PI_VT);
         const f32x2 lw = *(const LAS f32x2*)(LW + tt * 64 + j0), la = *(const LAS f32x2*)(LA + tt * 64 + j0), lg = *(const LAS f32x2*)(LG + tt * 64 + j0);
         const f32x2 xr = *(const LAS f32x2*)(XR + tt * 64 + j0), xk = *(const LAS f32x2*)(XK + tt * 64 + j0), xv = *(const LAS f32x2*)(XV + tt * 64 + j0);
         const float wd0 = __expf(-0.6065306597126334f * sigm(c_w0.x + lw.x)), wd1 = __expf(-0.6065306597126334f * sigm(c_w0.y + lw.y));
@@ -796,26 +802,37 @@
             if (jp == 0) ((float*)(F.ws + WS_RK))[(size_t)(r0 + tt) * 8 + h] = rkp;
         }
     });
-    __syncthreads();
-    if (tid < 128) { const int sl = tid >> 6, j = tid & 63; if (sl == 0 || act1) { LAS float* FW = (LAS float*)(F.lds + sl * P_SLOT + P_FW); LAS float* WC = (LAS float*)(F.lds + sl * P_SLOT + P_WC); float wc = 1.0f;
-#pragma unroll
-        for (int s = 0; s < 16; ++s) { wc *= FW[s * 64 + j]; WC[s * 64 + j] = wc; } } }
-    __syncthreads();
+    PP_BAR();
+    if (tid < 128) { const int sl = tid >> 6, j = tid & 63; if (sl == 0 || act1) { LAS float* FW = (LAS float*)(F.lds + sl * P_SLOT + P_FW); LAS float* WC = (LAS float*)(F.lds + sl * P_SLOT + P_WC); float wc = 1.0f; float fwv[16];
+#pragma unroll
+        for (int s = 0; s < 16; ++s) fwv[s] = FW[s * 64 + j];
+        __builtin_amdgcn_sched_barrier(0);
+#pragma unroll
+        for (int s = 0; s < 16; ++s) { wc *= fwv[s]; WC[s * 64 + j] = wc; } } }
+    PP_BAR();
     PP_SLOTS({
         LAS float* XR = (LAS float*)(L + P_XR); LAS float* FK = (LAS float*)(L + P_FK); LAS float* FA = (LAS float*)(L + P_FA); LAS float* FB = (LAS float*)(L + P_FB);
         LAS float* WC = (LAS float*)(L + P_WC); LAS bf16* E1 = (LAS bf16*)(L + P_E1); LAS bf16* E2 = (LAS bf16*)(L + P_E2); LAS float* ATF = (LAS float*)(L + P_ATF); LAS float* RTF = (LAS float*)(L + P_RTF);
-        LAS bf16* I_BK = (LAS bf16*)(L + P_IMG + IMG_BK); LAS float* I_W16 = (LAS float*)(L + P_IMG + IMG_W16);
-        const int s = tt;
-        _Pragma("unroll") for (int e = 0; e < 2; ++e) { const int j = j0 + e;
-            const float wp = s > 0 ? WC[(s - 1) * 64 + j] : 1.0f, wcv = WC[s * 64 + j], w16 = WC[15 * 64 + j], iw = 1.0f / wcv;
-            const float at = wp * FA[s * 64 + j], rt = wcv * XR[s * 64 + j], bh = FB[s * 64 + j] * iw, kh = FK[s * 64 + j] * iw;
-            E1[s * 72 + j] = (bf16)f2bf(bh); E1[(16 + s) * 72 + j] = (bf16)f2bf(kh); E2[s * 72 + j] = (bf16)f2bf(at); E2[(16 + s) * 72 + j] = (bf16)f2bf(rt);
-            ATF[s * 64 + j] = at; RTF[s * 64 + j] = rt;
-            I_BK[j * 32 + s] = (bf16)f2bf(bh * w16); I_BK[j * 32 + 16 + s] = (bf16)f2bf(kh * w16);
-            if (s == 0) { const int jt = j >> 5, jj = j & 31, hi_ = (jj >> 2) & 1, r_ = (jj & 3) + 4 * (jj >> 3); I_W16[hi_ * 32 + jt * 16 + r_] = w16; }
+        LAS bf16* I_BK = (LAS bf16*)(L + P_IMG + PI_BK); LAS float* I_W16 = (LAS float*)(L + P_IMG + PI_W16);
+        {
+            const int s = tt;
+            const f32x2 wcv = *(const LAS f32x2*)(WC + s * 64 + j0); f32x2 wp = (f32x2){1.0f, 1.0f}; if (s > 0) wp = *(const LAS f32x2*)(WC + (s - 1) * 64 + j0);
+            const f32x2 fa = *(const LAS f32x2*)(FA + s * 64 + j0), xr = *(const LAS f32x2*)(XR + s * 64 + j0), fb = *(const LAS f32x2*)(FB + s * 64 + j0), fk = *(const LAS f32x2*)(FK + s * 64 + j0);
+            const float iw0 = __builtin_amdgcn_rcpf(wcv.x), iw1 = __builtin_amdgcn_rcpf(wcv.y);
+            const float at0 = wp.x * fa.x, at1 = wp.y * fa.y, rt0 = wcv.x * xr.x, rt1 = wcv.y * xr.y;
+            *(LAS unsigned*)(E1 + s * 72 + j0) = pk2(fb.x * iw0, fb.y * iw1); *(LAS unsigned*)(E1 + (16 + s) * 72 + j0) = pk2(fk.x * iw0, fk.y * iw1);
+            *(LAS unsigned*)(E2 + s * 72 + j0) = pk2(at0, at1); *(LAS unsigned*)(E2 + (16 + s) * 72 + j0) = pk2(rt0, rt1);
+            *(LAS f32x2*)(ATF + s * 64 + j0) = (f32x2){at0, at1}; *(LAS f32x2*)(RTF + s * 64 + j0) = (f32x2){rt0, rt1};
+        }
+        {
+            const int j = tid & 63, ug = tid >> 6; const float w16 = WC[15 * 64 + j];
+            float bw_[2], kw_[2];
+            _Pragma("unroll") for (int e = 0; e < 2; ++e) { const int u = 2 * ug + e; const float sc = w16 * __builtin_amdgcn_rcpf(WC[u * 64 + j]); bw_[e] = FB[u * 64 + j] * sc; kw_[e] = FK[u * 64 + j] * sc; }
+            *(LAS unsigned*)(I_BK + j * BKS + 2 * ug) = pk2(bw_[0], bw_[1]); *(LAS unsigned*)(I_BK + j * BKS + 16 + 2 * ug) = pk2(kw_[0], kw_[1]);
+            if (ug == 0) { const int jt = j >> 5, jj = j & 31, hi_ = (jj >> 2) & 1, r_ = (jj & 3) + 4 * (jj >> 3); I_W16[hi_ * 32 + jt * 16 + r_] = w16; }
         }
     });
-    __syncthreads();
+    PP_BAR();
     if (wave < 2 && (wave == 0 || act1)) {
         LAS unsigned char* L = F.lds + wave * P_SLOT; LAS bf16* E1 = (LAS bf16*)(L + P_E1); LAS bf16* E2 = (LAS bf16*)(L + P_E2); LAS float* M = (LAS float*)(L + P_M);
         const int m = lane & 31, hh = lane >> 5;
@@ -824,53 +841,85 @@
         for (int ks = 0; ks < 4; ++ks) { const bf16x8 af = *(const LAS bf16x8*)(E1 + m * 72 + 16 * ks + 8 * hh), bfv = *(const LAS bf16x8*)(E2 + m * 72 + 16 * ks + 8 * hh); d = __builtin_amdgcn_mfma_f32_32x32x16_bf16(af, bfv, d, 0, 0, 0); }
 #pragma unroll
         for (int r = 0; r < 16; ++r) { const int mr = crow(r, hh), nc = m; const int u = mr & 15, s = nc & 15; const bool keep = (nc < 16) ? (u < s) : (u <= s);
-            M[mr * 33 + nc] = keep ? d[r] : 0.0f; }
-    }
-    __syncthreads();
-    if ((tid & 63) < 16 && tid < 128 && (tid < 64 || act1)) { const int sl = tid >> 6, rr = tid & 15; LAS float* M = (LAS float*)(F.lds + sl * P_SLOT + P_M); LAS float* T = (LAS float*)(F.lds + sl * P_SLOT + P_T); float t[16];
+            M[mr * MS + nc] = keep ? d[r] : 0.0f; }
+    }
+    PP_BAR();
+    if ((tid & 63) < 16 && tid < 128 && (tid < 64 || act1)) { const int sl = tid >> 6, rr = tid & 15; LAS float* M = (LAS float*)(F.lds + sl * P_SLOT + P_M); LAS float* T = (LAS float*)(F.lds + sl * P_SLOT + P_T);
+        float mb[16][16];
+#pragma unroll
+        for (int s = 1; s < 16; ++s)
+#pragma unroll
+            for (int u = 0; u < s; ++u) mb[u][s] = M[u * MS + s];
+        __builtin_amdgcn_sched_barrier(0);
+        float t[16];
 #pragma unroll
         for (int s = 0; s < 16; ++s) { float acc = (rr == s) ? 1.0f : 0.0f;
 #pragma unroll
-            for (int u = 0; u < s; ++u) acc += t[u] * M[u * 33 + s];
+            for (int u = 0; u < s; ++u) acc += t[u] * mb[u][s];
             t[s] = acc; }
 #pragma unroll
-        for (int s = 0; s < 16; ++s) T[rr * 17 + s] = t[s]; }
-    __syncthreads();
+        for (int s = 0; s < 16; ++s) T[rr * TS + s] = t[s]; }
+    PP_BAR();
     PP_SLOTS({
         LAS float* ATF = (LAS float*)(L + P_ATF); LAS float* M = (LAS float*)(L + P_M); LAS float* T = (LAS float*)(L + P_T); LAS float* PTF = (LAS float*)(L + P_PTF); LAS float* QF = (LAS float*)(L + P_QF);
-        LAS bf16* I_PT = (LAS bf16*)(L + P_IMG + IMG_PT); LAS bf16* I_QT = (LAS bf16*)(L + P_IMG + IMG_QT);
-        const int s = tt; float p0 = 0.f, p1 = 0.f;
-        _Pragma("unroll") for (int u = 0; u < 16; ++u) { const float tv = T[u * 17 + s]; const f32x2 av = *(const LAS f32x2*)(ATF + u * 64 + j0); p0 += tv * av.x; p1 += tv * av.y; }
-        *(LAS f32x2*)(PTF + s * 64 + j0) = (f32x2){p0, p1}; *(LAS unsigned*)(I_PT + s * 64 + j0) = pk2(p0, p1);
-        if (tid < 256) { const int u = tid >> 4, sq = tid & 15; float q = 0.f;
-            _Pragma("unroll") for (int x = 0; x < 16; ++x) q += M[(16 + u) * 33 + x] * T[x * 17 + sq];
-            QF[u * 17 + sq] = q; I_QT[sq * 16 + u] = (bf16)f2bf(q); }
+        LAS bf16* I_PT = (LAS bf16*)(L + P_IMG + PI_PT); LAS bf16* I_QT = (LAS bf16*)(L + P_IMG + PI_QT);
+        if (tid < 128) {
+            const int sq = tid >> 4, jq = tid & 15; f32x4 pa = (f32x4){0.f, 0.f, 0.f, 0.f}, pb = pa;
+            f32x2 tv_[16]; f32x4 av_[16];
+            _Pragma("unroll") for (int u = 0; u < 16; ++u) { tv_[u] = *(const LAS f32x2*)(T + u * TS + 2 * sq); av_[u] = *(const LAS f32x4*)(ATF + u * 64 + 4 * jq); }
+            __builtin_amdgcn_sched_barrier(0);
+            _Pragma("unroll") for (int u = 0; u < 16; ++u) { pa += av_[u] * tv_[u].x; pb += av_[u] * tv_[u].y; }
+            *(LAS f32x4*)(PTF + (2 * sq) * 64 + 4 * jq) = pa; *(LAS f32x4*)(PTF + (2 * sq + 1) * 64 + 4 * jq) = pb;
+            *(LAS v2u*)(I_PT + (2 * sq) * 64 + 4 * jq) = (v2u){pk2(pa[0], pa[1]), pk2(pa[2], pa[3])}; *(LAS v2u*)(I_PT + (2 * sq + 1) * 64 + 4 * jq) = (v2u){pk2(pb[0], pb[1]), pk2(pb[2], pb[3])};
+        } else if (tid >= 256 && tid < 320) {
+            const int u = (tid - 256) >> 2, s4 = (tid & 3) * 4; f32x4 q = (f32x4){0.f, 0.f, 0.f, 0.f};
+            float mk_[16]; f32x4 t4_[16];
+            _Pragma("unroll") for (int x = 0; x < 16; ++x) { mk_[x] = M[(16 + u) * MS + x]; t4_[x] = *(const LAS f32x4*)(T + x * TS + s4); }
+            __builtin_amdgcn_sched_barrier(0);
+            _Pragma("unroll") for (int x = 0; x < 16; ++x) q += t4_[x] * mk_[x];
+            _Pragma("unroll") for (int e = 0; e < 4; ++e) { QF[u * 17 + s4 + e] = q[e]; I_QT[(s4 + e) * 16 + u] = (bf16)f2bf(q[e]); }
+        }
     });
-    __syncthreads();
+    PP_BAR();
     PP_SLOTS({
         LAS float* RTF = (LAS float*)(L + P_RTF); LAS float* M = (LAS float*)(L + P_M); LAS float* PTF = (LAS float*)(L + P_PTF); LAS float* QF = (LAS float*)(L + P_QF);
-        LAS bf16* I_PT = (LAS bf16*)(L + P_IMG + IMG_PT); LAS bf16* I_QT = (LAS bf16*)(L + P_IMG + IMG_QT);
-        const int s = tt; const f32x2 rv = *(const LAS f32x2*)(RTF + s * 64 + j0); float p0 = rv.x, p1 = rv.y;
-        _Pragma("unroll") for (int u = 0; u < 16; ++u) { const float mv = M[u * 33 + 16 + s]; const f32x2 pv = *(const LAS f32x2*)(PTF + u * 64 + j0); p0 += mv * pv.x; p1 += mv * pv.y; }
-        *(LAS unsigned*)(I_PT + (16 + s) * 64 + j0) = pk2(p0, p1);
-        if (tid < 256) { const int u = tid >> 4, sq = tid & 15; float q = M[(16 + u) * 33 + 16 + sq];
-            _Pragma("unroll") for (int x = 0; x < 16; ++x) q += QF[u * 17 + x] * M[x * 33 + 16 + sq];
-            I_QT[(16 + sq) * 16 + u] = (bf16)f2bf(q); }
+        LAS bf16* I_PT = (LAS bf16*)(L + P_IMG + PI_PT); LAS bf16* I_QT = (LAS bf16*)(L + P_IMG + PI_QT);
+        if (tid < 128) {
+            const int sq = tid >> 4, jq = tid & 15; f32x4 pa = *(const LAS f32x4*)(RTF + (2 * sq) * 64 + 4 * jq), pb = *(const LAS f32x4*)(RTF + (2 * sq + 1) * 64 + 4 * jq);
+            f32x2 mv_[16]; f32x4 pv_[16];
+            _Pragma("unroll") for (int u = 0; u < 16; ++u) { mv_[u] = *(const LAS f32x2*)(M + u * MS + 16 + 2 * sq); pv_[u] = *(const LAS f32x4*)(PTF + u * 64 + 4 * jq); }
+            __builtin_amdgcn_sched_barrier(0);
+            _Pragma("unroll") for (int u = 0; u < 16; ++u) { pa += pv_[u] * mv_[u].x; pb += pv_[u] * mv_[u].y; }
+            *(LAS v2u*)(I_PT + (16 + 2 * sq) * 64 + 4 * jq) = (v2u){pk2(pa[0], pa[1]), pk2(pa[2], pa[3])}; *(LAS v2u*)(I_PT + (17 + 2 * sq) * 64 + 4 * jq) = (v2u){pk2(pb[0], pb[1]), pk2(pb[2], pb[3])};
+        } else if (tid >= 256 && tid < 320) {
+            const int u = (tid - 256) >> 2, s4 = (tid & 3) * 4; f32x4 q = *(const LAS f32x4*)(M + (16 + u) * MS + 16 + s4);
+            float qf_[16]; f32x4 m4_[16];
+            _Pragma("unroll") for (int x = 0; x < 16; ++x) { qf_[x] = QF[u * 17 + x]; m4_[x] = *(const LAS f32x4*)(M + x * MS + 16 + s4); }
+            __builtin_amdgcn_sched_barrier(0);
+            _Pragma("unroll") for (int x = 0; x < 16; ++x) q += m4_[x] * qf_[x];
+            _Pragma("unroll") for (int e = 0; e < 4; ++e) I_QT[(16 + s4 + e) * 16 + u] = (bf16)f2bf(q[e]);
+        }
     });
-    __syncthreads();
+    PP_BAR();
     PP_SLOTS({
         const int nl = n - nbase;
         unsigned char* dst = F.ws + WS_IMG + ((size_t)chain * NBLK_H1 + nl) * IMG_BYTES;
-        for (int q = tid; q < IMG_BYTES / 16; q += NTHR) *(v4u*)(dst + q * 16) = *(const LAS v4u*)(L + P_IMG + q * 16);
+        for (int q = tid; q < IMG_BYTES / 16; q += NTHR) {
+            int so;
+            if (q < 256) so = PI_PT + q * 16; else if (q < 512) so = PI_BK + ((q - 256) >> 2) * (BKS * 2) + ((q - 256) & 3) * 16;
+            else if (q < 640) so = PI_VT + (q - 512) * 16; else if (q < 704) so = PI_QT + (q - 640) * 16; else so = PI_W16 + (q - 704) * 16;
+            const v2u lo = *(const LAS v2u*)(L + P_IMG + so), hh = *(const LAS v2u*)(L + P_IMG + so + 8);
+            *(v4u*)(dst + q * 16) = (v4u){lo.x, lo.y, hh.x, hh.y}; }
     });
     asm volatile("s_waitcnt lgkmcnt(0)\n\ts_barrier" ::: "memory");
     }
 #undef PP_LOAD
+#undef PP_BAR
 #undef PP_SLOTS
 }
 
 constexpr int SL_PT = 0, SL_BK = 4352, SL_VT = SL_BK + 5120, SL_QT = SL_VT + 3072, SL_W16 = SL_QT + 1536, SL_BUF = SL_W16 + 256;
-constexpr int SL_YL = 2 * SL_BUF, SL_END = SL_YL + 2 * 4096;
+constexpr int SL_YL = 3 * SL_BUF, SL_END = SL_YL + 2 * 4096;
 static_assert((SL_BUF % 16) == 0 && SL_END <= 131072, "scan lds map");
 
 __device__ __forceinline__ void rwkv_scan(Frame& F, CArgs& A, int chain, int nlo, int nhi) {
@@ -898,33 +947,39 @@
 #define S3_LOAD(m, pf) do { const int mm_ = (m) < cnt ? (m) : cnt - 1; const unsigned char* ip_ = img0 + (size_t)mm_ * IMG_BYTES; pf[0] = *(const v4u*)(ip_ + lsrc[0]); pf[1] = *(const v4u*)(ip_ + lsrc[1]); } while (0)
 #define S3_LAND(buf, pf) do { *(LAS v4u*)(L + (buf) * SL_BUF + ldst[0]) = pf[0]; if (lok[1]) *(LAS v4u*)(L + (buf) * SL_BUF + ldst[1]) = pf[1]; } while (0)
 #define S3_PLOAD(m, gg, xv, rk) do { const int mm_ = (m) < cnt ? (m) : cnt - 1; const int nn_ = nlo + mm_; const size_t r0_ = nn_ == 0 ? (size_t)MR : (size_t)(b * SEQ + 16 * (nn_ - 1)); \
-        const unsigned char* vt_ = img0 + (size_t)mm_ * IMG_BYTES + IMG_VT + pc * 32 + pt * 2; \
-        gg = *(const v2u*)(Gp + (r0_ + pt) * 512); rk = RKp[(r0_ + pt) * 8]; \
-        xv[0] = bf2f(*(const bf16*)(vt_)); xv[1] = bf2f(*(const bf16*)(vt_ + 32)); xv[2] = bf2f(*(const bf16*)(vt_ + 64)); xv[3] = bf2f(*(const bf16*)(vt_ + 96)); } while (0)
+        gg = *(const v2u*)(Gp + (r0_ + pt) * 512); rk = RKp[(r0_ + pt) * 8]; (void)xv; } while (0)
 #define S3_HELP(m, pfN, ggC, xvC, rkC) do { \
-        const int cb = (m) & 1; \
-        if ((m) + 1 < cnt) S3_LAND(cb ^ 1, pfN); \
-        S3_LOAD((m) + 3, pfN); \
+        const int cb = (m) & 1; const int b3n = b3 == 2 ? 0 : b3 + 1; \
+        if ((m) + 1 < cnt) S3_LAND(b3n, pfN); \
+        S3_LOAD((m) + 5, pfN); \
         S3_BAR(); \
         if (pw) { const f32x4 y = *(const LAS f32x4*)(L + SL_YL + cb * 4096 + (pt * 64 + pc) * 4); \
           const int nn_ = nlo + (m); const int r0 = nn_ == 0 ? MR : b * SEQ + 16 * (nn_ - 1); \
           const float mean = sum16((y[0] + y[1]) + (y[2] + y[3])) * (1.0f / 64.0f); const f32x4 d = y - mean; \
           const float var = sum16((d[0] * d[0] + d[1] * d[1]) + (d[2] * d[2] + d[3] * d[3])) * (1.0f / 64.0f); const float rs = rsqrtf(var + 64e-5f); \
           const float g0 = bflo(ggC.x), g1 = bfhi(ggC.x), g2 = bflo(ggC.y), g3 = bfhi(ggC.y); \
+          { const LAS bf16* vl_ = (const LAS bf16*)(L + b3 * SL_BUF + SL_VT) + pc * 24 + pt; xvC[0] = bf2f(vl_[0]); xvC[1] = bf2f(vl_[24]); xvC[2] = bf2f(vl_[48]); xvC[3] = bf2f(vl_[72]); } \
           const float o0 = (d[0] * rs * c_lg[0] + c_lb[0] + rkC * xvC[0]) * g0, o1 = (d[1] * rs * c_lg[1] + c_lb[1] + rkC * xvC[1]) * g1, \
                       o2 = (d[2] * rs * c_lg[2] + c_lb[2] + rkC * xvC[2]) * g2, o3 = (d[3] * rs * c_lg[3] + c_lb[3] + rkC * xvC[3]) * g3; \
           if (nn_ > 0 || b == 0) { v2u ov; ov.x = pk2(o0, o1); ov.y = pk2(o2, o3); *(v2u*)(Y1 + (size_t)(r0 + pt) * DM + 512 + 64 * h + pc) = ov; } } \
-        S3_PLOAD((m) + 2, ggC, xvC, rkC); \
+        S3_PLOAD((m) + 4, ggC, xvC, rkC); b3 = b3n; \
     } while (0)
-        v4u pfA[2], pfB[2]; v2u ggA, ggB; float xvA[4], xvB[4], rkA, rkB;
-        S3_LOAD(0, pfA); S3_LAND(0, pfA); S3_LOAD(1, pfB); S3_LOAD(2, pfA);
-        S3_PLOAD(0, ggA, xvA, rkA); S3_PLOAD(1, ggB, xvB, rkB);
+        v4u pf0[2], pf1[2], pf2[2], pf3[2]; v2u gg0, gg1, gg2, gg3; float xv0[4], xv1[4], xv2[4], xv3[4], rk0, rk1, rk2, rk3;
+        int b3 = 0;
+        S3_LOAD(0, pf0); S3_LAND(0, pf0); S3_LOAD(1, pf1); S3_LOAD(2, pf2); S3_LOAD(3, pf3); S3_LOAD(4, pf0);
+        S3_PLOAD(0, gg0, xv0, rk0); S3_PLOAD(1, gg1, xv1, rk1); S3_PLOAD(2, gg2, xv2, rk2); S3_PLOAD(3, gg3, xv3, rk3);
         S3_BAR();
+        int m = 0;
 #pragma unroll 1
-        for (int m = 0; m < cnt; m += 2) {
-            S3_HELP(m, pfB, ggA, xvA, rkA);
-            if (m + 1 < cnt) S3_HELP(m + 1, pfA, ggB, xvB, rkB);
-        }
+        for (; m + 3 < cnt; m += 4) {
+            S3_HELP(m, pf1, gg0, xv0, rk0);
+            S3_HELP(m + 1, pf2, gg1, xv1, rk1);
+            S3_HELP(m + 2, pf3, gg2, xv2, rk2);
+            S3_HELP(m + 3, pf0, gg3, xv3, rk3);
+        }
+        if (m < cnt) { S3_HELP(m, pf1, gg0, xv0, rk0); ++m; }
+        if (m < cnt) { S3_HELP(m, pf2, gg1, xv1, rk1); ++m; }
+        if (m < cnt) { S3_HELP(m, pf3, gg2, xv2, rk2); ++m; }
 #undef S3_LOAD
 #undef S3_LAND
 #undef S3_PLOAD
@@ -935,11 +990,12 @@
         float* zs = (float*)(F.ws + WS_ZS) + ((size_t)(chain * 2 + it) * 2 * 64 + lane) * 16;
         if (nlo > 0) { z0 = *(const f32x16*)zs; z1 = *(const f32x16*)(zs + 64 * 16); }
         S3_BAR();
+        int b3 = 0;
 #define S3_PK(dst, zz, o) do { dst.x = pg8::cvt_pk_bf16(zz[o + 0], zz[o + 1]); dst.y = pg8::cvt_pk_bf16(zz[o + 2], zz[o + 3]); dst.z = pg8::cvt_pk_bf16(zz[o + 4], zz[o + 5]); dst.w = pg8::cvt_pk_bf16(zz[o + 6], zz[o + 7]); } while (0)
 #pragma unroll 1
         for (int m = 0; m < cnt; ++m) {
             const int cb = m & 1;
-            const LAS unsigned char* B_ = L + cb * SL_BUF;
+            const LAS unsigned char* B_ = L + b3 * SL_BUF; b3 = b3 == 2 ? 0 : b3 + 1;
             const bf16x8 vfr = *(const LAS bf16x8*)(B_ + SL_VT + (32 * it + qi) * 48 + hi * 16);
             const bf16x8 qf = *(const LAS bf16x8*)(B_ + SL_QT + qi * 48 + hi * 16);
             v4u aw[4];
@@ -1130,6 +1186,9 @@
             unsigned zb_; asm volatile("s_mov_b32 %0, 0" : "=s"(zb_));
             const bool t0 = (wave_s == 0) && (__builtin_amdgcn_mbcnt_hi(~0u, __builtin_amdgcn_mbcnt_lo(~0u, zb_)) == 0u);
             xcd_barrier((unsigned*)(ab_->ws + WS_CTL) + 1024, (volatile LAS unsigned*)((LAS unsigned char*)lds + MISC_OFF) + 8, t0);
+#ifdef BAR_PROBE
+            if (p == 5) { for (int rep_ = 0; rep_ < BAR_PROBE; ++rep_) xcd_barrier((unsigned*)(ab_->ws + WS_CTL) + 1024, (volatile LAS unsigned*)((LAS unsigned char*)lds + MISC_OFF) + 8, t0); }
+#endif
         }
 #endif
     }
```
